# Kernel optimization log

Measured on AMD Instinct MI355X. Metric: run time of the kernel, lower is better.

Reference implementation:

```python
"""Hybrid streaming-encoder trunk: DEPTH Hymba-style parallel-head-group layers.

Each layer (pre-RMSNorm before every sub-layer, plain residual adds):
  h += 0.5 * SwiGLU_1(rmsnorm(h))                      # macaron half-step FFN
  u  = rmsnorm(h); p = u @ w_in                         # ONE combined input projection
  y  = concat[ RWKV7_group(p[:, :, :RWKV_COLS]),        # RWKV-7 time mixing, 16 heads x 64
               FoX_group(p[:, :, RWKV_COLS:]) ]         # forgetting attention, 8 heads x 128
  h += y @ w_out                                        # ONE output projection
  h += 0.5 * SwiGLU_2(rmsnorm(h))                      # macaron half-step FFN
16 learned meta tokens are prepended before layer 0 and dropped after the final RMSNorm.
Both mixers are frame-causal (a frame reads only itself and earlier frames).

Inputs: x (BATCH, SEQ, D_MODEL) float32; per-layer parameters stacked on a leading
DEPTH axis; meta_tokens (N_META, D_MODEL); final_norm (D_MODEL,).
Output: (BATCH, SEQ, D_MODEL).
"""
import jax, jax.numpy as jnp
from jax import lax

D_MODEL = 2048
BATCH = 8
SEQ = 4096
DEPTH = 4

N_META = 16
D_MIX = D_MODEL
RWKV_WIDTH = D_MIX // 2
RWKV_HEAD = 64
RWKV_HEADS = RWKV_WIDTH // RWKV_HEAD
FOX_WIDTH = D_MIX - RWKV_WIDTH
FOX_HEAD = 128
FOX_HEADS = FOX_WIDTH // FOX_HEAD
W_LORA = 64
A_LORA = 64
G_LORA = 160
RWKV_COLS = 3 * RWKV_WIDTH + W_LORA + A_LORA + G_LORA
FOX_COLS = 3 * FOX_WIDTH + FOX_HEADS
D_IN = RWKV_COLS + FOX_COLS
D_FF = ((8 * D_MODEL // 3 + 255) // 256) * 256
Q_BLOCK = 128
NORM_EPS = 1e-6
LNX_EPS = 64e-5
L2_EPS = 1e-12
NEG_INF = -1e30


def rmsnorm(x, g):
    xf = x.astype(jnp.float32)
    y = xf * lax.rsqrt(jnp.mean(xf * xf, axis=-1, keepdims=True) + NORM_EPS)
    return (y * g.astype(jnp.float32)).astype(x.dtype)


def swiglu_ffn(x, w_gu, w_down):
    gate, up = jnp.split(x @ w_gu, 2, axis=-1)
    return (jax.nn.silu(gate) * up) @ w_down


def token_shift(p, mu):
    prev = jnp.pad(p, ((0, 0), (1, 0), (0, 0)))[:, :-1]
    return p + (prev - p) * mu


def rwkv7_scan(r, w, k, v, a, b):
    """All (B, L, H, N) float32. State S (B, H, N_value, N_key):
    S_t = S_{t-1} (diag(w_t) + a_t b_t^T) + v_t k_t^T ;  y_t = S_t r_t."""
    B, L, H, N = r.shape

    def step(S, inp):
        r_t, w_t, k_t, v_t, a_t, b_t = inp
        sa = jnp.einsum('bhvk,bhk->bhv', S, a_t)
        S = (S * w_t[:, :, None, :] + sa[..., None] * b_t[:, :, None, :]
             + v_t[..., None] * k_t[:, :, None, :])
        return S, jnp.einsum('bhvk,bhk->bhv', S, r_t)

    xs = tuple(jnp.swapaxes(t, 0, 1) for t in (r, w, k, v, a, b))
    S0 = jnp.zeros((B, H, N, N), jnp.float32)
    _, ys = lax.scan(step, S0, xs)
    return jnp.swapaxes(ys, 0, 1)


def rwkv7_group(p, mu, w0, w_up, a0, a_up, g_up, k_k, k_a, r_k, lnx_w, lnx_b):
    """RWKV-7 time mixing. p: (B, L, RWKV_COLS) -> (B, L, RWKV_WIDTH)."""
    B, L, _ = p.shape
    pf = token_shift(p.astype(jnp.float32), mu)
    c1 = RWKV_WIDTH
    c2, c3 = 2 * c1, 3 * c1
    c4 = c3 + W_LORA
    c5 = c4 + A_LORA
    r, k, v = pf[..., :c1], pf[..., c1:c2], pf[..., c2:c3]
    wd, ad, gd = pf[..., c3:c4], pf[..., c4:c5], pf[..., c5:]
    w_log = -jax.nn.softplus(-(w0 + jnp.tanh(wd) @ w_up)) - 0.5
    decay = jnp.exp(-jnp.exp(w_log))
    a = jax.nn.sigmoid(a0 + ad @ a_up)
    g = jax.nn.sigmoid(gd) @ g_up

    def heads(t):
        return t.reshape(B, L, RWKV_HEADS, RWKV_HEAD)

    kk = heads(k * k_k)
    kk = kk / jnp.maximum(jnp.sqrt(jnp.sum(kk * kk, axis=-1, keepdims=True)), L2_EPS)
    k = k * (1.0 + (a - 1.0) * k_a)
    rh, kh, vh, ah = heads(r), heads(k), heads(v), heads(a)
    y = rwkv7_scan(rh, heads(decay), kh, vh, -kk, kk * ah)
    mean = jnp.mean(y, axis=-1, keepdims=True)
    var = jnp.mean(jnp.square(y - mean), axis=-1, keepdims=True)
    y = ((y - mean) * lax.rsqrt(var + LNX_EPS)).reshape(B, L, RWKV_WIDTH) * lnx_w + lnx_b
    bonus = jnp.sum(rh * kh * r_k, axis=-1, keepdims=True) * vh
    out = (y + bonus.reshape(B, L, RWKV_WIDTH)) * g
    return out.astype(p.dtype)


def fox_group(p, b_f, out_gain):
    """Forgetting attention. p: (B, L, FOX_COLS) -> (B, L, FOX_WIDTH).
    logit[t, s] = q_t.k_s / sqrt(d) + sum_{s<j<=t} log f_j,  s <= t."""
    B, L, _ = p.shape
    W = FOX_WIDTH

    def heads(t):
        return jnp.transpose(t.reshape(B, L, FOX_HEADS, FOX_HEAD), (0, 2, 1, 3))

    q, k, v = heads(p[..., :W]), heads(p[..., W:2 * W]), heads(p[..., 2 * W:3 * W])
    log_f = jax.nn.log_sigmoid((p[..., 3 * W:] + b_f).astype(jnp.float32))
    c = jnp.transpose(jnp.cumsum(log_f, axis=1), (0, 2, 1))
    n_blocks = -(-L // Q_BLOCK)
    Lp = n_blocks * Q_BLOCK
    pad4 = ((0, 0), (0, 0), (0, Lp - L), (0, 0))
    q, k, v = [jnp.pad(t, pad4) for t in (q, k, v)]
    c = jnp.pad(c, ((0, 0), (0, 0), (0, Lp - L)))
    pos = jnp.arange(Lp)
    scale = FOX_HEAD ** -0.5
    outs = []
    for i in range(n_blocks):
        q0, q1 = i * Q_BLOCK, (i + 1) * Q_BLOCK
        s = jnp.einsum('bhqd,bhkd->bhqk', q[:, :, q0:q1], k[:, :, :q1]).astype(jnp.float32) * scale
        s = s + c[:, :, q0:q1, None] - c[:, :, None, :q1]
        mask = pos[None, :q1] <= pos[q0:q1, None]
        pr = jax.nn.softmax(jnp.where(mask, s, NEG_INF), axis=-1)
        outs.append(jnp.einsum('bhqk,bhkd->bhqd', pr.astype(v.dtype), v[:, :, :q1]))
    o = jnp.concatenate(outs, axis=2)[:, :, :L]
    o = jnp.transpose(o, (0, 2, 1, 3)).reshape(B, L, W)
    return rmsnorm(o, out_gain)


def setup_inputs(seed: int = 0) -> dict:
    key = jax.random.key(seed)
    ks = jax.random.split(key, 26)
    f32 = jnp.float32

    def nrm(k, shape, s):
        return jax.random.normal(k, shape, f32) * s

    def gain(k, shape):
        return 1.0 + 0.02 * jax.random.normal(k, shape, f32)

    return {
        "x": nrm(ks[0], (BATCH, SEQ, D_MODEL), 1.0),
        "meta_tokens": nrm(ks[1], (N_META, D_MODEL), 1.0),
        "ffn1_norm": gain(ks[2], (DEPTH, D_MODEL)),
        "ffn1_w_gu": nrm(ks[3], (DEPTH, D_MODEL, 2 * D_FF), D_MODEL ** -0.5),
        "ffn1_w_down": nrm(ks[4], (DEPTH, D_FF, D_MODEL), D_FF ** -0.5),
        "mix_norm": gain(ks[5], (DEPTH, D_MODEL)),
        "w_in": nrm(ks[6], (DEPTH, D_MODEL, D_IN), D_MODEL ** -0.5),
        "rwkv_mu": jax.random.uniform(ks[7], (DEPTH, RWKV_COLS), f32),
        "rwkv_w0": jax.random.uniform(ks[8], (DEPTH, RWKV_WIDTH), f32, -2.5, 0.5),
        "rwkv_w_up": nrm(ks[9], (DEPTH, W_LORA, RWKV_WIDTH), 0.5 * W_LORA ** -0.5),
        "rwkv_a0": nrm(ks[10], (DEPTH, RWKV_WIDTH), 0.1),
        "rwkv_a_up": nrm(ks[11], (DEPTH, A_LORA, RWKV_WIDTH), 0.5 * A_LORA ** -0.5),
        "rwkv_g_up": nrm(ks[12], (DEPTH, G_LORA, RWKV_WIDTH), G_LORA ** -0.5),
        "rwkv_k_k": 0.85 + nrm(ks[13], (DEPTH, RWKV_WIDTH), 0.05),
        "rwkv_k_a": 1.0 + nrm(ks[14], (DEPTH, RWKV_WIDTH), 0.05),
        "rwkv_r_k": nrm(ks[15], (DEPTH, RWKV_HEADS, RWKV_HEAD), 0.1),
        "rwkv_lnx_w": gain(ks[16], (DEPTH, RWKV_WIDTH)),
        "rwkv_lnx_b": nrm(ks[17], (DEPTH, RWKV_WIDTH), 0.02),
        "fox_b_f": jax.random.uniform(ks[18], (DEPTH, FOX_HEADS), f32, 1.0, 5.0),
        "fox_out_norm": gain(ks[19], (DEPTH, FOX_WIDTH)),
        "w_out": nrm(ks[20], (DEPTH, D_MIX, D_MODEL), D_MIX ** -0.5),
        "ffn2_norm": gain(ks[21], (DEPTH, D_MODEL)),
        "ffn2_w_gu": nrm(ks[22], (DEPTH, D_MODEL, 2 * D_FF), D_MODEL ** -0.5),
        "ffn2_w_down": nrm(ks[23], (DEPTH, D_FF, D_MODEL), D_FF ** -0.5),
        "final_norm": gain(ks[24], (D_MODEL,)),
    }


def reference(x, meta_tokens, ffn1_norm, ffn1_w_gu, ffn1_w_down, mix_norm, w_in,
              rwkv_mu, rwkv_w0, rwkv_w_up, rwkv_a0, rwkv_a_up, rwkv_g_up, rwkv_k_k,
              rwkv_k_a, rwkv_r_k, rwkv_lnx_w, rwkv_lnx_b, fox_b_f, fox_out_norm, w_out,
              ffn2_norm, ffn2_w_gu, ffn2_w_down, final_norm):
    B = x.shape[0]
    meta = jnp.broadcast_to(meta_tokens.astype(x.dtype)[None], (B, N_META, D_MODEL))
    h = jnp.concatenate([meta, x], axis=1)
    for l in range(DEPTH):
        h = h + 0.5 * swiglu_ffn(rmsnorm(h, ffn1_norm[l]), ffn1_w_gu[l], ffn1_w_down[l])
        p = rmsnorm(h, mix_norm[l]) @ w_in[l]
        y_rwkv = rwkv7_group(p[..., :RWKV_COLS], rwkv_mu[l], rwkv_w0[l], rwkv_w_up[l],
                             rwkv_a0[l], rwkv_a_up[l], rwkv_g_up[l], rwkv_k_k[l],
                             rwkv_k_a[l], rwkv_r_k[l], rwkv_lnx_w[l], rwkv_lnx_b[l])
        y_fox = fox_group(p[..., RWKV_COLS:], fox_b_f[l], fox_out_norm[l])
        h = h + jnp.concatenate([y_rwkv, y_fox], axis=-1) @ w_out[l]
        h = h + 0.5 * swiglu_ffn(rmsnorm(h, ffn2_norm[l]), ffn2_w_gu[l], ffn2_w_down[l])
    return rmsnorm(h, final_norm)[:, N_META:]
```

## Files before the change

kernel.hip:

```cpp
#include <hip/hip_runtime.h>
#include <hip/hip_bf16.h>
#include <cstdio>
#include <cstdint>

#define LAS __attribute__((address_space(3)))
namespace cfg {
constexpr int DM = 2048, NBATCH = 8, SEQ = 4096, NMETA = 16, DEPTH = 4;
constexpr int MMAIN = NBATCH * SEQ;
constexpr int MROWS = MMAIN + 256;
constexpr int DFF = 5632, NGU = 2 * DFF;
constexpr int RW = 1024, RH = 64, RNH = 16;
constexpr int FW = 1024, FH = 128, FNH = 8;
constexpr int RWKV_COLS = 3360, DIN = 6440;
constexpr int NIN = 6656;
constexpr int PRW = 3072, PSW = 512, QKVW = 3072;
constexpr int SEQP = 4160;
constexpr float NORM_EPS = 1e-6f, LNX_EPS = 64e-5f;
constexpr int NSS = 13;
constexpr size_t al256(size_t x) { return (x + 255) & ~(size_t)255; }
constexpr size_t WS_CTL = 0;
constexpr size_t CTL_BYTES = 65536;
constexpr size_t WS_SS = WS_CTL + CTL_BYTES;
constexpr size_t SS_BYTES = al256((size_t)NSS * 8 * MROWS * 4);
constexpr size_t ZERO_BYTES = CTL_BYTES + SS_BYTES;
constexpr size_t WS_SSM = WS_SS + SS_BYTES;
constexpr size_t SSM_BYTES = (size_t)NSS * 2048 * 4;
constexpr size_t WS_HMETA = WS_SSM + SSM_BYTES;
constexpr size_t WS_HB = WS_HMETA + (size_t)256 * DM * 4;
constexpr size_t WS_Y = WS_HB + (size_t)MROWS * DM * 2;
constexpr size_t WS_OVL = WS_Y + (size_t)MROWS * DM * 2;
constexpr size_t WS_ACT = WS_OVL;
constexpr size_t WS_PR = WS_OVL;
constexpr size_t WS_PS = WS_PR + (size_t)MROWS * PRW * 2;
constexpr size_t WS_QKV = WS_PS + (size_t)MROWS * PSW * 4;
constexpr size_t OVL_A = (size_t)MROWS * DFF * 2, OVL_B = (size_t)MROWS * PRW * 2 + (size_t)MROWS * PSW * 4 + (size_t)NBATCH * SEQP * QKVW * 2;
constexpr size_t WS_W = WS_OVL + al256(OVL_A > OVL_B ? OVL_A : OVL_B);
constexpr size_t W_GU = (size_t)NGU * DM * 2, W_D = (size_t)DM * DFF * 2, W_IN = (size_t)NIN * DM * 2, W_OUT = (size_t)DM * DM * 2;
constexpr size_t WO_GU1 = 0, WO_D1 = WO_GU1 + W_GU, WO_IN = WO_D1 + W_D, WO_OUT = WO_IN + W_IN, WO_GU2 = WO_OUT + W_OUT, WO_D2 = WO_GU2 + W_GU, W_LAYER = WO_D2 + W_D;
constexpr size_t WS_END = WS_W + (size_t)DEPTH * W_LAYER;
constexpr int LDS_BYTES = 147456;
constexpr int LDS_BARW = LDS_BYTES - 16;
}
__device__ __forceinline__ int ltid() { int t = (int)threadIdx.x; asm volatile("" : "+v"(t)); return t; }
__device__ __forceinline__ int lbid() { int t = (int)blockIdx.x; asm volatile("" : "+s"(t)); return t; }
__device__ __forceinline__ int lzero() { int t = 0; asm volatile("" : "+v"(t)); return t; }
namespace pg8 {
#define PG8_LAS __attribute__((address_space(3)))
typedef unsigned short bf16_t;
typedef short bf16x8 __attribute__((ext_vector_type(8)));
typedef float f32x4 __attribute__((ext_vector_type(4)));
typedef unsigned u32x4 __attribute__((ext_vector_type(4)));
constexpr int BM = 256, BK = 64, HALF = 128, HTB = HALF * BK * 2  , STAGE_BYTES = 8 * HTB, NXCD = 8, WGM = 8;

__host__ __device__ __forceinline__ int lds_byte(int r, int c) { const int st = (r >> 4) * 2 + (c >> 5), rr = r & 15, cc = c & 31, ob = rr * 64 + cc * 2; return st * 1024 + (ob ^ (((ob >> 9) & 1) << 5)); }
__host__ __device__ __forceinline__ void stage_rc(int b, int& R, int& C) { const int st = b / 1024, sb = b % 1024, swz = sb ^ (((sb >> 9) & 1) << 5); R = (st >> 1) * 16 + swz / 64; C = (st & 1) * 32 + (swz % 64) / 2; }
__host__ __device__ __forceinline__ int perm32(int rho) { const int n = rho >> 4, i = rho & 15; return 8 * (i >> 2) + 4 * n + (i & 3); }

struct Unit { int pm, pn; };
struct Gemm { const bf16_t* A; const bf16_t* Bt; int M, N, K; };

struct StaticOrder {
    int nM, nN, nwg, G, c;
    __host__ __device__ void init(int M, int N, int G_, int c_) { nM = M / BM; nN = N / BM; nwg = nM * nN; G = G_; c = c_; }
    __host__ __device__ bool next(int i, Unit& u) const {
        const long L = (long)i * G + c; if (L >= nwg) return false;
        int wgid = (int)L; { const int q = nwg / NXCD, r = nwg % NXCD, xcd = wgid % NXCD, off = wgid / NXCD; wgid = (xcd < r ? xcd * (q + 1) : r * (q + 1) + (xcd - r) * q) + off; }
        const int nig = WGM * nN, gid = wgid / nig, fm = gid * WGM, gsz = (nM - fm) < WGM ? (nM - fm) : WGM;
        u.pm = fm + ((wgid % nig) % gsz); u.pn = (wgid % nig) / gsz; return true;
    }
    __device__ __forceinline__ void a_ready(const Unit&) const {}
    __device__ __forceinline__ void done(const Unit&) const {}
};

__device__ __forceinline__ unsigned cvt_pk_bf16(float lo, float hi) { unsigned r; asm volatile("v_cvt_pk_bf16_f32 %0, %1, %2" : "=v"(r) : "v"(lo), "v"(hi)); return r; }
typedef float f32x2 __attribute__((ext_vector_type(2)));
__device__ __forceinline__ f32x2 gelu_pk(f32x2 v) {
    const f32x2 av = __builtin_elementwise_abs(v), d = av * 0.2316418882f + 1.0f;
    f32x2 t; t.x = __builtin_amdgcn_rcpf(d.x); t.y = __builtin_amdgcn_rcpf(d.y);
    f32x2 q = t * 0.5307027145f + (-0.7265760135f); q = q * t + 0.7107068705f; q = q * t + (-0.142248368f); q = q * t + 0.127414796f; q = q * t;
    const f32x2 s = (v * v) * (-0.72134752044f);
    f32x2 e; e.x = __builtin_amdgcn_exp2f(s.x); e.y = __builtin_amdgcn_exp2f(s.y);
    const f32x2 m = v * (q * e), r = v - m;
    f32x2 o; o.x = v.x < 0.f ? m.x : r.x; o.y = v.y < 0.f ? m.y : r.y; return o;
}
__device__ __forceinline__ float rs_of(const float* ss, int row) { float s = 0.f;
#pragma unroll
    for (int t = 0; t < 8; ++t) s += ss[(size_t)t * 33024 + row];
    return __builtin_amdgcn_rsqf(s * (1.0f / 2048.0f) + 1e-6f); }
__device__ __forceinline__ float silu_f(float x) { return x * __builtin_amdgcn_rcpf(1.0f + __builtin_amdgcn_exp2f(-1.4426950408889634f * x)); }

struct EpiGU {
    static constexpr bool PERM = true, AFTER_DRAIN = false;
    bf16_t* act; const float* ss;
    __device__ __forceinline__ void operator()(const f32x4 (&acc)[2][2][4][2], const Unit& u, int wr, int wc, int fr, int fq) const {
        const int row0 = u.pm * BM + wr * 64 + fr, col0 = u.pn * 128 + wc * 32 + 8 * fq;
#pragma unroll
        for (int ai = 0; ai < 2; ++ai)
#pragma unroll
            for (int m = 0; m < 4; ++m) { const int row = row0 + ai * HALF + m * 16; const float rs = rs_of(ss, row);
                const f32x4 g0 = acc[ai][0][m][0] * rs, g1 = acc[ai][0][m][1] * rs, u0 = acc[ai][1][m][0] * rs, u1 = acc[ai][1][m][1] * rs;
                u32x4 w;
                w.x = cvt_pk_bf16(silu_f(g0[0]) * u0[0], silu_f(g0[1]) * u0[1]); w.y = cvt_pk_bf16(silu_f(g0[2]) * u0[2], silu_f(g0[3]) * u0[3]);
                w.z = cvt_pk_bf16(silu_f(g1[0]) * u1[0], silu_f(g1[1]) * u1[1]); w.w = cvt_pk_bf16(silu_f(g1[2]) * u1[2], silu_f(g1[3]) * u1[3]);
                *(u32x4*)(act + (size_t)row * 5632 + col0) = w; }
    }
};
struct EpiRes {
    static constexpr bool PERM = false, AFTER_DRAIN = false;
    float* hmain; bf16_t* hb; float* ssn; float alpha; PG8_LAS float* red;
    __device__ __forceinline__ void operator()(const f32x4 (&acc)[2][2][4][2], const Unit& u, int wr, int wc, int fr, int fq) const {
        typedef unsigned u32x2v __attribute__((ext_vector_type(2)));
        float* base = hmain + (size_t)u.pm * BM * 2048;
        bf16_t* bbase = hb + (size_t)u.pm * BM * 2048;
        const int rl0 = wr * 64 + fr; unsigned off = (unsigned)(rl0 * 2048 + u.pn * BM + wc * 32 + 4 * fq);
#pragma unroll
        for (int ai = 0; ai < 2; ++ai)
#pragma unroll
            for (int m = 0; m < 4; ++m) { const unsigned o = off + (unsigned)((ai * HALF + m * 16) * 2048); float sq = 0.f;
#pragma unroll
                for (int bj = 0; bj < 2; ++bj)
#pragma unroll
                    for (int n = 0; n < 2; ++n) { const unsigned oo = o + bj * HALF + n * 16; f32x4 hv = *(const f32x4*)(base + oo); hv = hv + acc[ai][bj][m][n] * alpha; *(f32x4*)(base + oo) = hv;
                        sq += (hv[0] * hv[0] + hv[1] * hv[1]) + (hv[2] * hv[2] + hv[3] * hv[3]);
                        u32x2v w; w.x = cvt_pk_bf16(hv[0], hv[1]); w.y = cvt_pk_bf16(hv[2], hv[3]); *(u32x2v*)(bbase + oo) = w; }
                sq += __shfl_xor(sq, 16); sq += __shfl_xor(sq, 32);
                if (fq == 0) red[(rl0 + ai * HALF + m * 16) * 4 + wc] = sq;
                asm volatile("" ::: "memory"); }
        asm volatile("s_waitcnt lgkmcnt(0)" ::: "memory"); __builtin_amdgcn_s_barrier(); asm volatile("" ::: "memory");
        if (wr == 0) { const int row = wc * 64 + fq * 16 + fr; const float s4 = (red[row * 4] + red[row * 4 + 1]) + (red[row * 4 + 2] + red[row * 4 + 3]); ssn[(size_t)u.pn * 33024 + u.pm * BM + row] = s4; }
    }
};
struct EpiP {
    static constexpr bool PERM = true, AFTER_DRAIN = false;
    bf16_t* pr; float* ps; bf16_t* qkv; const float* ss;
    __device__ __forceinline__ void operator()(const f32x4 (&acc)[2][2][4][2], const Unit& u, int wr, int wc, int fr, int fq) const {
        const int row0 = u.pm * BM + wr * 64 + fr, cl = wc * 32 + 8 * fq;
#pragma unroll
        for (int ai = 0; ai < 2; ++ai)
#pragma unroll
            for (int m = 0; m < 4; ++m) { const int row = row0 + ai * HALF + m * 16; const float rs = rs_of(ss, row);
#pragma unroll
                for (int bj = 0; bj < 2; ++bj) { const f32x4 v0 = acc[ai][bj][m][0] * rs, v1 = acc[ai][bj][m][1] * rs;
                    if (u.pn >= 12 && u.pn < 14) { float* d = ps + (size_t)row * 512 + (u.pn - 12) * 256 + bj * HALF + cl; *(f32x4*)d = v0; *(f32x4*)(d + 4) = v1; }
                    else { u32x4 w; w.x = cvt_pk_bf16(v0[0], v0[1]); w.y = cvt_pk_bf16(v0[2], v0[3]); w.z = cvt_pk_bf16(v1[0], v1[1]); w.w = cvt_pk_bf16(v1[2], v1[3]);
                        if (u.pn < 12) *(u32x4*)(pr + (size_t)row * 3072 + u.pn * 256 + bj * HALF + cl) = w;
                        else { const int c = (u.pn - 14) * 256 + bj * HALF + cl;
                            const int b = row >> 12, s = row & 4095; *(u32x4*)(qkv + ((size_t)b * 4160 + 64 + s) * 3072 + c) = w; } } } }
    }
};
template <class Epi, class Sched, bool ALIGN_EPI = false, bool SP2 = false>
__device__ __forceinline__ void gemm_phase(PG8_LAS unsigned char* lds, const Gemm g, const Sched& S, const Epi& E) {
    const int tid = ltid(), wid = __builtin_amdgcn_readfirstlane(tid >> 6), lane = tid & 63, wr = wid >> 2, wc = wid & 3, fr = lane & 15, fq = lane >> 4;
    const int K = g.K, nt = K / BK;
    unsigned voffA[2], voffB[2];
#pragma unroll
    for (int i = 0; i < 2; ++i) { int R, C; stage_rc(tid * 16 + i * 8192, R, C); const int Rb = Epi::PERM ? ((R & ~31) + perm32(R & 31)) : R;
        voffA[i] = (unsigned)(R * K + C) * 2u; voffB[i] = (unsigned)(Rb * K + C) * 2u; }
    const size_t kstep = (size_t)(BK * 2);
    const size_t hstep = (size_t)HALF * K * 2;
    const size_t tstep = 2 * hstep;
    const unsigned ldsw = (unsigned)wid * 1024u;
    const int aoff = lds_byte(wr * 64 + fr, fq * 8), boff = lds_byte(wc * 32 + fr, fq * 8);
#define PG8_SA(b, h) (((b) * 2 + (h)) * HTB)
#define PG8_SB(b, h) ((4 + (b) * 2 + (h)) * HTB)
#define PG8_STAGE(bufoff, gbase, voff) do { _Pragma("unroll") for (int _i = 0; _i < 2; ++_i) \
        __builtin_amdgcn_global_load_lds((const unsigned*)((const char*)(gbase) + (voff)[_i]), (PG8_LAS unsigned*)(lds + (bufoff) + ldsw + _i * 8192), 16, 0, 0); } while (0)
#define PG8_LDA(dst, b, h) do { _Pragma("unroll") for (int m = 0; m < 4; ++m) _Pragma("unroll") for (int k = 0; k < 2; ++k) dst[m][k] = *(const PG8_LAS bf16x8*)(lds + PG8_SA(b, h) + aoff + m * 2048 + k * 1024); } while (0)
#define PG8_LDB(dst, b, h) do { _Pragma("unroll") for (int n = 0; n < 2; ++n) _Pragma("unroll") for (int k = 0; k < 2; ++k) dst[n][k] = *(const PG8_LAS bf16x8*)(lds + PG8_SB(b, h) + boff + n * 2048 + k * 1024); } while (0)
#define PG8_MMA(ai, bj, At, Bt) do { __builtin_amdgcn_s_setprio(1); _Pragma("unroll") for (int m = 0; m < 4; ++m) _Pragma("unroll") for (int n = 0; n < 2; ++n) _Pragma("unroll") for (int k = 0; k < 2; ++k) \
        acc[ai][bj][m][n] = __builtin_amdgcn_mfma_f32_16x16x32_bf16(Bt[n][k], At[m][k], acc[ai][bj][m][n], 0, 0, 0); __builtin_amdgcn_s_setprio(0); } while (0)
#define PG8_WAIT_V(n) asm volatile("s_waitcnt vmcnt(" #n ")" ::: "memory")
#define PG8_WAIT_L(n) asm volatile("s_waitcnt lgkmcnt(" #n ")" ::: "memory")
#define PG8_BAR __builtin_amdgcn_s_barrier()
#define PG8_SCHED __builtin_amdgcn_sched_barrier(0)
    Unit cur, nxt; int ui = 0;
    if (!S.next(0, cur)) return;
    f32x4 acc[2][2][4][2];
#pragma unroll
    for (int a = 0; a < 2; ++a)
#pragma unroll
        for (int b = 0; b < 2; ++b)
#pragma unroll
            for (int m = 0; m < 4; ++m)
#pragma unroll
                for (int n = 0; n < 2; ++n) acc[a][b][m][n] = (f32x4){0.f, 0.f, 0.f, 0.f};
    bf16x8 At[4][2], B0[2][2], B1[2][2];
    const char* cA = (const char*)g.A + (size_t)cur.pm * tstep; const char* cB = (const char*)g.Bt + (size_t)cur.pn * tstep;
    S.a_ready(cur);
    if constexpr (SP2) {
        PG8_STAGE(PG8_SB(0, 0), cB, voffB); PG8_STAGE(PG8_SB(0, 1), cB + hstep, voffB); PG8_STAGE(PG8_SA(0, 0), cA, voffA); PG8_STAGE(PG8_SA(0, 1), cA + hstep, voffA);
        if (wr == 1) PG8_BAR;
        PG8_WAIT_V(2); PG8_BAR;
        PG8_STAGE(PG8_SB(1, 0), cB + kstep, voffB); PG8_STAGE(PG8_SA(1, 0), cA + kstep, voffA); PG8_STAGE(PG8_SB(1, 1), cB + hstep + kstep, voffB);
        PG8_WAIT_V(6); PG8_BAR;
    } else {
        PG8_STAGE(PG8_SB(0, 0), cB, voffB); PG8_STAGE(PG8_SA(0, 0), cA, voffA); PG8_STAGE(PG8_SB(0, 1), cB + hstep, voffB); PG8_STAGE(PG8_SA(0, 1), cA + hstep, voffA);
        if (wr == 1) PG8_BAR;
        PG8_WAIT_V(4); PG8_BAR;
        PG8_STAGE(PG8_SB(1, 0), cB + kstep, voffB); PG8_STAGE(PG8_SA(1, 0), cA + kstep, voffA); PG8_STAGE(PG8_SB(1, 1), cB + hstep + kstep, voffB);
        PG8_WAIT_V(6); PG8_BAR;
    }
    for (;;) {
        const bool has_next = S.next(ui + 1, nxt);
        const char* nA = has_next ? (const char*)g.A + (size_t)nxt.pm * tstep : cA; const char* nB = has_next ? (const char*)g.Bt + (size_t)nxt.pn * tstep : cB;
        for (int t = 0; t < nt; t += 2) {
            const bool last = (t == nt - 2);
            const char* a1 = cA + (size_t)(t + 1) * kstep;
            const char* a2 = last ? nA : cA + (size_t)(t + 2) * kstep; const char* b2 = last ? nB : cB + (size_t)(t + 2) * kstep;
            const char* a3 = a2 + kstep; const char* b3 = b2 + kstep;
            if (last && has_next) S.a_ready(nxt);
            if constexpr (SP2) {
            PG8_LDB(B0, 0, 0); PG8_LDB(B1, 0, 1); PG8_SCHED; PG8_LDA(At, 0, 0); PG8_STAGE(PG8_SA(1, 1), a1 + hstep, voffA);
            PG8_WAIT_V(8); PG8_WAIT_L(0); PG8_BAR; PG8_MMA(0, 0, At, B0); PG8_MMA(0, 1, At, B1); PG8_BAR; PG8_SCHED;
            PG8_LDA(At, 0, 1); PG8_STAGE(PG8_SB(0, 0), b2, voffB); PG8_STAGE(PG8_SB(0, 1), b2 + hstep, voffB); PG8_STAGE(PG8_SA(0, 0), a2, voffA);
            PG8_WAIT_V(8); PG8_WAIT_L(0); PG8_BAR; PG8_MMA(1, 0, At, B0); PG8_MMA(1, 1, At, B1); PG8_BAR; PG8_SCHED;
            PG8_LDB(B0, 1, 0); PG8_LDB(B1, 1, 1); PG8_SCHED; PG8_LDA(At, 1, 0); PG8_STAGE(PG8_SA(0, 1), a2 + hstep, voffA);
            PG8_WAIT_V(8); PG8_WAIT_L(0); PG8_BAR; PG8_MMA(0, 0, At, B0); PG8_MMA(0, 1, At, B1); PG8_BAR; PG8_SCHED;
            PG8_LDA(At, 1, 1); PG8_STAGE(PG8_SB(1, 0), b3, voffB); PG8_STAGE(PG8_SB(1, 1), b3 + hstep, voffB); PG8_STAGE(PG8_SA(1, 0), a3, voffA);
            PG8_WAIT_V(8); PG8_WAIT_L(0); PG8_BAR; PG8_MMA(1, 0, At, B0); PG8_MMA(1, 1, At, B1); PG8_BAR; PG8_SCHED;
            } else {
            PG8_LDB(B0, 0, 0); PG8_SCHED; PG8_LDA(At, 0, 0); PG8_STAGE(PG8_SA(1, 1), a1 + hstep, voffA);
            PG8_WAIT_L(8); PG8_BAR; PG8_WAIT_L(0); PG8_MMA(0, 0, At, B0); PG8_BAR; PG8_SCHED;
            PG8_LDB(B1, 0, 1); PG8_STAGE(PG8_SB(0, 0), b2, voffB);
            PG8_BAR; PG8_WAIT_L(0); PG8_MMA(0, 1, At, B1); PG8_BAR;
            PG8_LDA(At, 0, 1); PG8_STAGE(PG8_SA(0, 0), a2, voffA);
            PG8_BAR; PG8_WAIT_L(0); PG8_MMA(1, 0, At, B0); PG8_BAR; PG8_SCHED;
            PG8_STAGE(PG8_SB(0, 1), b2 + hstep, voffB);
            PG8_WAIT_V(6); PG8_BAR; PG8_MMA(1, 1, At, B1); PG8_BAR;
            PG8_LDB(B0, 1, 0); PG8_SCHED; PG8_LDA(At, 1, 0); PG8_STAGE(PG8_SA(0, 1), a2 + hstep, voffA);
            PG8_WAIT_L(8); PG8_BAR; PG8_WAIT_L(0); PG8_MMA(0, 0, At, B0); PG8_BAR; PG8_SCHED;
            PG8_LDB(B1, 1, 1); PG8_STAGE(PG8_SB(1, 0), b3, voffB);
            PG8_BAR; PG8_WAIT_L(0); PG8_MMA(0, 1, At, B1); PG8_BAR;
            PG8_LDA(At, 1, 1); PG8_STAGE(PG8_SA(1, 0), a3, voffA);
            PG8_BAR; PG8_WAIT_L(0); PG8_MMA(1, 0, At, B0); PG8_BAR; PG8_SCHED;
            PG8_STAGE(PG8_SB(1, 1), b3 + hstep, voffB);
            PG8_WAIT_V(6); PG8_BAR; PG8_MMA(1, 1, At, B1); PG8_BAR;
            }
        }
        if constexpr (ALIGN_EPI) { if (wr == 0) PG8_BAR; }
        if constexpr (!Epi::AFTER_DRAIN) { E(acc, cur, wr, wc, fr, fq); S.done(cur); }
        if (!has_next) break;
#pragma unroll
        for (int a = 0; a < 2; ++a)
#pragma unroll
            for (int b = 0; b < 2; ++b)
#pragma unroll
                for (int m = 0; m < 4; ++m)
#pragma unroll
                    for (int n = 0; n < 2; ++n) acc[a][b][m][n] = (f32x4){0.f, 0.f, 0.f, 0.f};
        cur = nxt; cA = nA; cB = nB; ++ui;
        if constexpr (ALIGN_EPI) { if (wr == 1) PG8_BAR; }
    }
    PG8_WAIT_V(0);
    if constexpr (!ALIGN_EPI) { if (wr == 0) PG8_BAR; }
    PG8_BAR;
    if constexpr (Epi::AFTER_DRAIN) { E.fused(acc, cur, wr, wc, fr, fq, lds, wid, lane); S.done(cur); }
#undef PG8_SA
#undef PG8_SB
#undef PG8_STAGE
#undef PG8_LDA
#undef PG8_LDB
#undef PG8_MMA
#undef PG8_WAIT_V
#undef PG8_WAIT_L
#undef PG8_BAR
#undef PG8_SCHED
}
}


#define XB_TMO      128
#define XB_XCNT(j)  (256  + 64 * (j))
#define XB_XSUB(j)  (1280 + 64 * (j))
#define XB_XGEN(j)  (2304 + 64 * (j))
#define XB_TOP      3328
#define XB_TOPGEN   3392
#define XCD_BAR_WORDS 3456
#define XB_SPIN_CAP (1u << 22)

__device__ __forceinline__ unsigned xb_ld(unsigned* p)              { return __hip_atomic_load(p, __ATOMIC_RELAXED, __HIP_MEMORY_SCOPE_AGENT); }
__device__ __forceinline__ unsigned xb_add(unsigned* p, unsigned v) { return __hip_atomic_fetch_add(p, v, __ATOMIC_RELAXED, __HIP_MEMORY_SCOPE_AGENT); }
__device__ __forceinline__ unsigned xb_xcc_id() { return (unsigned)__builtin_amdgcn_s_getreg((3 << 11) | 20) & 0xFu; }
#define XB_SPIN(cond, bar) do { unsigned _sp = 0; while (cond) { __builtin_amdgcn_s_sleep(1); \
    if ((++_sp & 255u) == 0u) { if (xb_ld(&(bar)[XB_TMO])) break; if (_sp > XB_SPIN_CAP) { atomicAdd(&(bar)[XB_TMO], 1u); break; } } } } while (0)

struct XcdBarrier {
    unsigned* bar; unsigned x;
    volatile LAS unsigned* st;
};

__device__ __forceinline__ XcdBarrier xcd_barrier_post(unsigned* bar, volatile LAS unsigned* st) {
    XcdBarrier b; b.bar = bar; b.x = xb_xcc_id(); b.st = st;
    if (threadIdx.x == 0) (void)xb_add(&bar[XB_XCNT(b.x)], 1u);
    return b;
}
__device__ __forceinline__ void xcd_barrier_complete(unsigned* bar, unsigned x, unsigned& nloc, unsigned& nx) {
    const unsigned G = gridDim.x * gridDim.y * gridDim.z;
    unsigned sum, cnt, mine, sp = 0u;
    for (;;) {
        sum = 0u; cnt = 0u; mine = 0u;
#pragma unroll
        for (unsigned j = 0; j < 16; ++j) { const unsigned c = xb_ld(&bar[XB_XCNT(j)]); sum += c; cnt += (c > 0u) ? 1u : 0u; mine = (j == x) ? c : mine; }
        if (sum == G) break;
        __builtin_amdgcn_s_sleep(1);
        if ((++sp & 255u) == 0u) { if (xb_ld(&bar[XB_TMO])) break; if (sp > XB_SPIN_CAP) { atomicAdd(&bar[XB_TMO], 1u); break; } }
    }
    nloc = mine > 0u ? mine : 1u; nx = cnt > 0u ? cnt : 1u;
}

__device__ __forceinline__ void xcd_barrier(const XcdBarrier& b) {
    asm volatile("s_waitcnt vmcnt(0)" ::: "memory");
    __syncthreads();
    if (threadIdx.x == 0) {
        unsigned* bar = b.bar;
        __builtin_amdgcn_s_waitcnt(0);
        unsigned nloc = b.st[0], nx = b.st[1];
        if (nloc == 0u) { xcd_barrier_complete(bar, b.x, nloc, nx); b.st[0] = nloc; b.st[1] = nx; }
        const unsigned old = xb_add(&bar[XB_XSUB(b.x)], 1u);
        const unsigned gen = old / nloc;
        if (old + 1u == (gen + 1u) * nloc) {
            __builtin_amdgcn_fence(__ATOMIC_RELEASE, "agent");
            asm volatile("s_waitcnt vmcnt(0)" ::: "memory");
            const unsigned og = xb_add(&bar[XB_TOP], 1u);
            const unsigned tg = og / nx;
            if (og + 1u == (tg + 1u) * nx) xb_add(&bar[XB_TOPGEN], 1u);
            else XB_SPIN(xb_ld(&bar[XB_TOPGEN]) == tg, bar);
            __builtin_amdgcn_fence(__ATOMIC_ACQUIRE, "agent");
            xb_add(&bar[XB_XGEN(b.x)], 1u);
            asm volatile("s_waitcnt vmcnt(0)" ::: "memory");
        } else {
            XB_SPIN(xb_ld(&bar[XB_XGEN(b.x)]) == gen, bar);
            __builtin_amdgcn_fence(__ATOMIC_ACQUIRE, "agent");
            asm volatile("s_waitcnt vmcnt(0)" ::: "memory");
        }
    }
    __syncthreads();
}


typedef unsigned short bf16_t;
typedef float f32x4 __attribute__((ext_vector_type(4)));
typedef unsigned u32x4 __attribute__((ext_vector_type(4)));
typedef unsigned u32x2 __attribute__((ext_vector_type(2)));
struct Params { const float* in[25]; float* out; unsigned char* ws; int ph_lo, ph_hi; };
#define CAS __attribute__((address_space(4)))
typedef const CAS Params* PP;
__device__ __forceinline__ PP launder(PP p) { asm volatile("" : "+s"(p)); return p; }
enum { I_X = 0, I_META, I_F1N, I_F1GU, I_F1D, I_MIXN, I_WIN, I_MU, I_W0, I_WUP, I_A0, I_AUP, I_GUP, I_KK, I_KA, I_RK, I_LNW, I_LNB, I_BF, I_FON, I_WOUT, I_F2N, I_F2GU, I_F2D, I_FINN };

typedef float f32x2_t __attribute__((ext_vector_type(2))); typedef __bf16 bf16x2v_t __attribute__((ext_vector_type(2)));
__device__ __forceinline__ unsigned pk_bf16(float lo, float hi) { f32x2_t v = {lo, hi}; bf16x2v_t b = __builtin_convertvector(v, bf16x2v_t); return __builtin_bit_cast(unsigned, b); }
__device__ __forceinline__ float bf2f(bf16_t b) { return __uint_as_float(((unsigned)b) << 16); }
__device__ __forceinline__ float wave_sum(float v) {
#pragma unroll
    for (int o = 32; o >= 1; o >>= 1) v += __shfl_xor(v, o);
    return v; }
__device__ __forceinline__ float wave_max(float v) {
#pragma unroll
    for (int o = 32; o >= 1; o >>= 1) v = fmaxf(v, __shfl_xor(v, o));
    return v; }
__device__ __forceinline__ float sigmoid_f(float x) { return __builtin_amdgcn_rcpf(1.0f + __expf(-x)); }

__device__ __forceinline__ void convert_tile(const float* __restrict__ src, bf16_t* __restrict__ dst, const float* __restrict__ gain, int K, int Nsrc, int kind, int tk, int tn, LAS float* T) {
    const int tid = ltid();
    {
        const int nl = (tid & 15) * 4, np = tn * 64 + nl; int sc;
        if (kind == 1) { const int pn = np >> 8, bj = (np >> 7) & 1, i = np & 127; sc = bj * cfg::DFF + pn * 128 + i; }
        else if (kind == 2) { sc = np < 3360 ? np : (np < 3368 ? 6432 + (np - 3360) : (np < 3584 ? -1 : 3360 + (np - 3584))); }
        else sc = np;
#pragma unroll
        for (int i = 0; i < 2; ++i) { const int kl = (tid >> 4) + 32 * i, k = tk * 64 + kl;
            f32x4 v = (f32x4){0.f, 0.f, 0.f, 0.f};
            if (sc >= 0) v = *(const f32x4*)(src + (size_t)k * Nsrc + sc);
            float g = 1.f; if (kind == 1 || kind == 2) g = gain[k]; else if (kind == 3) g = (k >= 1024) ? gain[k - 1024] : 1.f;
            T[kl * 65 + nl] = v[0] * g; T[kl * 65 + nl + 1] = v[1] * g; T[kl * 65 + nl + 2] = v[2] * g; T[kl * 65 + nl + 3] = v[3] * g; }
    }
    __syncthreads();
    {
        const int nl = tid >> 3, k8 = (tid & 7) * 8; u32x4 w;
        w.x = pk_bf16(T[(k8 + 0) * 65 + nl], T[(k8 + 1) * 65 + nl]); w.y = pk_bf16(T[(k8 + 2) * 65 + nl], T[(k8 + 3) * 65 + nl]);
        w.z = pk_bf16(T[(k8 + 4) * 65 + nl], T[(k8 + 5) * 65 + nl]); w.w = pk_bf16(T[(k8 + 6) * 65 + nl], T[(k8 + 7) * 65 + nl]);
        *(u32x4*)(dst + (size_t)(tn * 64 + nl) * K + tk * 64 + k8) = w;
    }
    __syncthreads();
}
__device__ __forceinline__ void phase_convert(PP P, LAS unsigned char* lds) {
    using namespace cfg;
    LAS float* T = (LAS float*)lds;
    constexpr int T_GU = (DM / 64) * (NGU / 64), T_D = (DFF / 64) * (DM / 64), T_IN = (DM / 64) * (NIN / 64), T_OUT = (DM / 64) * (DM / 64);
    constexpr int T_LAYER = 2 * T_GU + 2 * T_D + T_IN + T_OUT;
    for (int t = lbid(); t < DEPTH * T_LAYER; t += gridDim.x) {
        const int l = t / T_LAYER; int r = t - l * T_LAYER;
        bf16_t* wl = (bf16_t*)(P->ws + WS_W + (size_t)l * W_LAYER);
        const float* src; bf16_t* dst; const float* gain = nullptr; int K, Nsrc, kind, ntn;
        if (r < T_GU) { src = P->in[I_F1GU] + (size_t)l * DM * NGU; dst = (bf16_t*)((unsigned char*)wl + WO_GU1); gain = P->in[I_F1N] + l * DM; K = DM; Nsrc = NGU; kind = 1; ntn = NGU / 64; }
        else if ((r -= T_GU) < T_D) { src = P->in[I_F1D] + (size_t)l * DFF * DM; dst = (bf16_t*)((unsigned char*)wl + WO_D1); K = DFF; Nsrc = DM; kind = 0; ntn = DM / 64; }
        else if ((r -= T_D) < T_IN) { src = P->in[I_WIN] + (size_t)l * DM * DIN; dst = (bf16_t*)((unsigned char*)wl + WO_IN); gain = P->in[I_MIXN] + l * DM; K = DM; Nsrc = DIN; kind = 2; ntn = NIN / 64; }
        else if ((r -= T_IN) < T_OUT) { src = P->in[I_WOUT] + (size_t)l * DM * DM; dst = (bf16_t*)((unsigned char*)wl + WO_OUT); gain = P->in[I_FON] + l * FW; K = DM; Nsrc = DM; kind = 3; ntn = DM / 64; }
        else if ((r -= T_OUT) < T_GU) { src = P->in[I_F2GU] + (size_t)l * DM * NGU; dst = (bf16_t*)((unsigned char*)wl + WO_GU2); gain = P->in[I_F2N] + l * DM; K = DM; Nsrc = NGU; kind = 1; ntn = NGU / 64; }
        else { r -= T_GU; src = P->in[I_F2D] + (size_t)l * DFF * DM; dst = (bf16_t*)((unsigned char*)wl + WO_D2); K = DFF; Nsrc = DM; kind = 0; ntn = DM / 64; }
        convert_tile(src, dst, gain, K, Nsrc, kind, r / ntn, r % ntn, T);
    }
}
__device__ __forceinline__ void phase_init(PP P) {
    using namespace cfg;
    const int lane = ltid() & 63, gw = lbid() * 8 + (ltid() >> 6), nw = gridDim.x * 8;
    float* hmeta = (float*)(P->ws + WS_HMETA); bf16_t* hb = (bf16_t*)(P->ws + WS_HB); float* ss0 = (float*)(P->ws + WS_SS);
    for (int row = gw; row < MROWS; row += nw) {
        const float* s = row < MMAIN ? P->in[I_X] + (size_t)row * DM : P->in[I_META] + (size_t)(row - MMAIN) * DM;
        float* d = row < MMAIN ? P->out + (size_t)row * DM : hmeta + (size_t)(row - MMAIN) * DM;
        float sq = 0.f;
#pragma unroll
        for (int i = 0; i < 8; ++i) { f32x4 v = (f32x4){0.f, 0.f, 0.f, 0.f}; if (row < MMAIN + NMETA) v = *(const f32x4*)(s + i * 256 + lane * 4);
            *(f32x4*)(d + i * 256 + lane * 4) = v; sq += (v[0] * v[0] + v[1] * v[1]) + (v[2] * v[2] + v[3] * v[3]);
            u32x2 w; w.x = pk_bf16(v[0], v[1]); w.y = pk_bf16(v[2], v[3]); *(u32x2*)(hb + (size_t)row * DM + i * 256 + lane * 4) = w; }
        sq = wave_sum(sq);
        if (lane < 8) ss0[(size_t)lane * MROWS + row] = lane == 0 ? sq : 0.f;
        if (row >= MMAIN && row < MMAIN + NMETA) { float* ssm0 = (float*)(P->ws + WS_SSM); ssm0[lane * 16 + (row - MMAIN)] = lane == 0 ? sq : 0.f; ssm0[(64 + lane) * 16 + (row - MMAIN)] = 0.f; }
    }
}
__device__ __forceinline__ void phase_foxnorm(PP P) {
    using namespace cfg;
    const int lane = ltid() & 63, gw = lbid() * 8 + (ltid() >> 6), nw = gridDim.x * 8;
    bf16_t* y = (bf16_t*)(P->ws + WS_Y);
    for (int row = gw; row < MMAIN + NMETA; row += nw) {
        bf16_t* p = y + (size_t)row * DM + 1024 + lane * 16;
        u32x4 a = *(const u32x4*)p, b = *(const u32x4*)(p + 8); float v[16];
#pragma unroll
        for (int i = 0; i < 4; ++i) { v[2 * i] = __uint_as_float(a[i] << 16); v[2 * i + 1] = __uint_as_float(a[i] & 0xffff0000u); v[8 + 2 * i] = __uint_as_float(b[i] << 16); v[8 + 2 * i + 1] = __uint_as_float(b[i] & 0xffff0000u); }
        float sq = 0.f;
#pragma unroll
        for (int i = 0; i < 16; ++i) sq += v[i] * v[i];
        sq = wave_sum(sq); const float rs = __builtin_amdgcn_rsqf(sq * (1.0f / 1024.0f) + NORM_EPS);
#pragma unroll
        for (int i = 0; i < 4; ++i) { a[i] = pk_bf16(v[2 * i] * rs, v[2 * i + 1] * rs); b[i] = pk_bf16(v[8 + 2 * i] * rs, v[8 + 2 * i + 1] * rs); }
        *(u32x4*)p = a; *(u32x4*)(p + 8) = b;
    }
}
__device__ __forceinline__ void phase_final(PP P) {
    using namespace cfg;
    const int lane = ltid() & 63, gw = lbid() * 8 + (ltid() >> 6), nw = gridDim.x * 8;
    const float* g = P->in[I_FINN];
    for (int row = gw; row < MMAIN; row += nw) {
        float* d = P->out + (size_t)row * DM; f32x4 v[8]; float sq = 0.f;
#pragma unroll
        for (int i = 0; i < 8; ++i) { v[i] = *(const f32x4*)(d + i * 256 + lane * 4); sq += (v[i][0] * v[i][0] + v[i][1] * v[i][1]) + (v[i][2] * v[i][2] + v[i][3] * v[i][3]); }
        sq = wave_sum(sq); const float rs = __builtin_amdgcn_rsqf(sq * (1.0f / 2048.0f) + NORM_EPS);
#pragma unroll
        for (int i = 0; i < 8; ++i) { const f32x4 gv = *(const f32x4*)(g + i * 256 + lane * 4); *(f32x4*)(d + i * 256 + lane * 4) = v[i] * rs * gv; }
    }
}

__device__ __forceinline__ void rwkv_simple(PP P, int l, int b, int h, LAS unsigned char* lds) {
    using namespace cfg;
    const int tid = ltid(), lane = tid & 63, wave = tid >> 6;
    LAS bf16_t* WUP = (LAS bf16_t*)lds; LAS bf16_t* AUP = WUP + 4096; LAS bf16_t* GUP = AUP + 4096;
    LAS float* RAW = (LAS float*)(lds + 36864); LAS float* LX = RAW + 17 * 480; LAS float* Rm = LX + 16 * 288;
    LAS float* Wm = Rm + 1024; LAS float* KPm = Wm + 1024; LAS float* Vm = KPm + 1024; LAS float* Am = Vm + 1024; LAS float* Bm = Am + 1024; LAS float* Gm = Bm + 1024;
    LAS float* BON = Gm + 1024; LAS float* YR = BON + 16;
    const bf16_t* PR = (const bf16_t*)(P->ws + WS_PR); const float* PS = (const float*)(P->ws + WS_PS); bf16_t* Y = (bf16_t*)(P->ws + WS_Y);
    const float* mu = P->in[I_MU] + l * RWKV_COLS;
    for (int e = tid; e < 64 * 64; e += 512) { const int i = e >> 6, j = e & 63;
        WUP[e] = (bf16_t)(pk_bf16(P->in[I_WUP][((size_t)l * 64 + i) * RW + h * 64 + j], 0.f) & 0xffffu);
        AUP[e] = (bf16_t)(pk_bf16(P->in[I_AUP][((size_t)l * 64 + i) * RW + h * 64 + j], 0.f) & 0xffffu); }
    for (int e = tid; e < 160 * 64; e += 512) { const int i = e >> 6, j = e & 63; GUP[e] = (bf16_t)(pk_bf16(P->in[I_GUP][((size_t)l * 160 + i) * RW + h * 64 + j], 0.f) & 0xffffu); }
    for (int e = tid; e < 480; e += 512) RAW[e] = 0.f;
    const int hj = h * 64 + lane;
    const float w0 = P->in[I_W0][l * RW + hj], a0 = P->in[I_A0][l * RW + hj], kkw = P->in[I_KK][l * RW + hj], kaw = P->in[I_KA][l * RW + hj], rkw = P->in[I_RK][l * RW + hj];
    const float lnw = P->in[I_LNW][l * RW + hj], lnb = P->in[I_LNB][l * RW + hj];
    const float mur = mu[hj], muk = mu[1024 + hj], muv = mu[2048 + hj];
    float S[16];
#pragma unroll
    for (int j = 0; j < 16; ++j) S[j] = 0.f;
    __syncthreads();
    for (int c = 0; c < 257; ++c) {
        const int row0 = (c == 0) ? MMAIN : b * SEQ + (c - 1) * 16;
        for (int e = tid; e < 16 * 480; e += 512) { const int t = e / 480, cc = e - t * 480; const int row = row0 + t; float v;
            if (cc < 192) v = bf2f(PR[(size_t)row * PRW + (cc >> 6) * 1024 + h * 64 + (cc & 63)]); else v = PS[(size_t)row * PSW + (cc - 192)];
            RAW[(t + 1) * 480 + cc] = v; }
        __syncthreads();
        for (int e = tid; e < 16 * 288; e += 512) { const int t = e / 288, i = e - t * 288; const float cur = RAW[(t + 1) * 480 + 192 + i], prv = RAW[t * 480 + 192 + i];
            const float x = cur + (prv - cur) * mu[3072 + i];
            LX[e] = i < 64 ? tanhf(x) : (i < 128 ? x : sigmoid_f(x)); }
        __syncthreads();
#pragma unroll 1
        for (int rep = 0; rep < 2; ++rep) { const int t = wave + 8 * rep;
            float aw = w0, aa = a0, ag = 0.f;
            for (int i = 0; i < 64; ++i) { aw += LX[t * 288 + i] * bf2f(WUP[i * 64 + lane]); aa += LX[t * 288 + 64 + i] * bf2f(AUP[i * 64 + lane]); }
            for (int i = 0; i < 160; ++i) ag += LX[t * 288 + 128 + i] * bf2f(GUP[i * 64 + lane]);
            const float sp = (aw < 0.f ? -aw : 0.f) + log1pf(__expf(-fabsf(aw)));
            const float dec = __expf(-__expf(-sp - 0.5f));
            const float alr = sigmoid_f(aa);
            const float rc = RAW[(t + 1) * 480 + lane], rp = RAW[t * 480 + lane]; const float r = rc + (rp - rc) * mur;
            const float kc = RAW[(t + 1) * 480 + 64 + lane], kp = RAW[t * 480 + 64 + lane]; const float k = kc + (kp - kc) * muk;
            const float vc = RAW[(t + 1) * 480 + 128 + lane], vp = RAW[t * 480 + 128 + lane]; const float v = vc + (vp - vc) * muv;
            const float kkr = k * kkw; const float nrm = sqrtf(wave_sum(kkr * kkr)); const float kk = kkr / fmaxf(nrm, 1e-12f);
            const float kmod = k * (1.0f + (alr - 1.0f) * kaw);
            const float bon = wave_sum(r * kmod * rkw);
            Rm[t * 64 + lane] = r; Wm[t * 64 + lane] = dec; KPm[t * 64 + lane] = kmod; Vm[t * 64 + lane] = v; Am[t * 64 + lane] = -kk; Bm[t * 64 + lane] = kk * alr; Gm[t * 64 + lane] = ag;
            if (lane == 0) BON[t] = bon; }
        __syncthreads();
        for (int e = tid; e < 480; e += 512) RAW[e] = RAW[16 * 480 + e];
        if (wave < 4) { const int vrow = 16 * wave + (lane & 15), q = lane >> 4;
#pragma unroll 1
            for (int t = 0; t < 16; ++t) { float a[16], w[16], bb[16], kk[16], rr[16];
#pragma unroll
                for (int g = 0; g < 4; ++g) { const f32x4 av = *(const LAS f32x4*)(Am + t * 64 + 16 * q + 4 * g), wv = *(const LAS f32x4*)(Wm + t * 64 + 16 * q + 4 * g), bv = *(const LAS f32x4*)(Bm + t * 64 + 16 * q + 4 * g),
                        kv = *(const LAS f32x4*)(KPm + t * 64 + 16 * q + 4 * g), rv = *(const LAS f32x4*)(Rm + t * 64 + 16 * q + 4 * g);
#pragma unroll
                    for (int i = 0; i < 4; ++i) { a[4 * g + i] = av[i]; w[4 * g + i] = wv[i]; bb[4 * g + i] = bv[i]; kk[4 * g + i] = kv[i]; rr[4 * g + i] = rv[i]; } }
                float sa = 0.f;
#pragma unroll
                for (int j = 0; j < 16; ++j) sa += S[j] * a[j];
                sa += __shfl_xor(sa, 16); sa += __shfl_xor(sa, 32);
                const float vv = Vm[t * 64 + vrow]; float y = 0.f;
#pragma unroll
                for (int j = 0; j < 16; ++j) { S[j] = S[j] * w[j] + (sa * bb[j] + vv * kk[j]); y += S[j] * rr[j]; }
                y += __shfl_xor(y, 16); y += __shfl_xor(y, 32);
                if (q == 0) YR[t * 64 + vrow] = y; } }
        __syncthreads();
        if (c > 0 || b == 0) {
#pragma unroll 1
            for (int rep = 0; rep < 2; ++rep) { const int t = wave + 8 * rep; const float yv = YR[t * 64 + lane];
                const float mean = wave_sum(yv) * (1.0f / 64.0f); const float d = yv - mean; const float var = wave_sum(d * d) * (1.0f / 64.0f);
                const float yn = d * __builtin_amdgcn_rsqf(var + LNX_EPS) * lnw + lnb;
                const float o = (yn + BON[t] * Vm[t * 64 + lane]) * Gm[t * 64 + lane];
                Y[(size_t)(row0 + t) * DM + hj] = (bf16_t)(pk_bf16(o, 0.f) & 0xffffu); } }
        __syncthreads();
    }
}

typedef short bf16x8_t __attribute__((ext_vector_type(8)));
typedef short bf16x4_t __attribute__((ext_vector_type(4)));
namespace rk {
constexpr int RAWF0 = 0, RAWF1 = 18432, RAWH0 = 36864, RAWH1 = 43008, LXB = 49152, RS = 58368, KS = 62464, VS = 66560, KKN = 70656, ATP = 74752, RTP = 76800, BTP = 78848, KTP = 80896,
              BHT = 82944, KHT = 84992, VT = 87040, GT = 89088, AAK = 89344, RB = 89856, RKM = 90368, TINV = 90880, GG = 91392, YR = 95488, BONP = 99584, LDS_END = 99840;
}
template <int CTRL> __device__ __forceinline__ float dpp_f(float v) { return __builtin_bit_cast(float, __builtin_amdgcn_update_dpp(0, __builtin_bit_cast(int, v), CTRL, 0xf, 0xf, true)); }
__device__ __forceinline__ float row_sum16(float v) { v += dpp_f<0xB1>(v); v += dpp_f<0x4E>(v); v += dpp_f<0x141>(v); v += dpp_f<0x140>(v); return v; }
__device__ __forceinline__ float rdlane(float v, int l) { return __builtin_bit_cast(float, __builtin_amdgcn_readlane(__builtin_bit_cast(int, v), l)); }
__device__ __forceinline__ float wave_sum_dpp(float v) { v = row_sum16(v); return (rdlane(v, 0) + rdlane(v, 16)) + (rdlane(v, 32) + rdlane(v, 48)); }
#define RK_BAR() do { asm volatile("s_waitcnt lgkmcnt(0)" ::: "memory"); __builtin_amdgcn_s_barrier(); asm volatile("" ::: "memory"); } while (0)
__device__ __forceinline__ bf16_t bf1(float x) { return (bf16_t)(pk_bf16(x, 0.f) & 0xffffu); }
__device__ __forceinline__ bf16x4_t pack4(float a, float b, float c, float d) { u32x2 w; w.x = pk_bf16(a, b); w.y = pk_bf16(c, d); return __builtin_bit_cast(bf16x4_t, w); }
__device__ __forceinline__ float fast_sigmoid(float x) { return __builtin_amdgcn_rcpf(1.0f + __expf(-x)); }
__device__ __forceinline__ float fast_tanh(float x) { return 1.0f - 2.0f * __builtin_amdgcn_rcpf(__expf(2.0f * x) + 1.0f); }

__device__ __forceinline__ void rwkv_chunked(PP P, int l, int b, int h, LAS unsigned char* lds) {
    using namespace cfg;
    const int tid = ltid(), lane = tid & 63, wave = __builtin_amdgcn_readfirstlane(tid >> 6), n = lane & 15, g = lane >> 4;
    const bf16_t* PR = (const bf16_t*)(P->ws + WS_PR); const float* PS = (const float*)(P->ws + WS_PS); bf16_t* Y = (bf16_t*)(P->ws + WS_Y);
    const float* mu = P->in[I_MU] + l * RWKV_COLS;
    LAS float* RSm = (LAS float*)(lds + rk::RS); LAS float* KSm = (LAS float*)(lds + rk::KS); LAS float* VSm = (LAS float*)(lds + rk::VS); LAS float* KKNm = (LAS float*)(lds + rk::KKN);
    LAS bf16_t* LXB = (LAS bf16_t*)(lds + rk::LXB);
    LAS bf16_t* ATp = (LAS bf16_t*)(lds + rk::ATP); LAS bf16_t* RTp = (LAS bf16_t*)(lds + rk::RTP); LAS bf16_t* BTp = (LAS bf16_t*)(lds + rk::BTP); LAS bf16_t* KTp = (LAS bf16_t*)(lds + rk::KTP);
    LAS bf16_t* BHt = (LAS bf16_t*)(lds + rk::BHT); LAS bf16_t* KHt = (LAS bf16_t*)(lds + rk::KHT); LAS bf16_t* Vt = (LAS bf16_t*)(lds + rk::VT);
    LAS float* GTm = (LAS float*)(lds + rk::GT);
    LAS bf16_t* AAKm = (LAS bf16_t*)(lds + rk::AAK); LAS bf16_t* RBm = (LAS bf16_t*)(lds + rk::RB); LAS bf16_t* RKm = (LAS bf16_t*)(lds + rk::RKM); LAS bf16_t* TINVm = (LAS bf16_t*)(lds + rk::TINV);
    LAS float* Gm = (LAS float*)(lds + rk::GG); LAS float* YRm = (LAS float*)(lds + rk::YR); LAS float* BONP = (LAS float*)(lds + rk::BONP);
    const int hj = h * 64 + lane;
    const float mur = mu[hj], muk = mu[1024 + hj], muv = mu[2048 + hj], kkw = P->in[I_KK][l * RW + hj], lnw = P->in[I_LNW][l * RW + hj], lnb = P->in[I_LNB][l * RW + hj];
    float mul[5];
#pragma unroll
    for (int q = 0; q < 5; ++q) mul[q] = (lane + 64 * q < 288) ? mu[3072 + lane + 64 * q] : 0.f;
    const int kw = wave & 3, key = 16 * kw + n, hk = h * 64 + key;
    const float w0k = P->in[I_W0][l * RW + hk], a0k = P->in[I_A0][l * RW + hk], kak = P->in[I_KA][l * RW + hk], rkk = P->in[I_RK][l * RW + hk];
    const int pp = 32 * (key >> 5) + 8 * ((key >> 2) & 3) + 4 * ((key >> 4) & 1) + (key & 3);
    bf16x8_t fA[2], fB[5];
    {
        const float* wu = P->in[I_WUP] + (size_t)l * 64 * RW + hk; const float* au = P->in[I_AUP] + (size_t)l * 64 * RW + hk; const float* gu = P->in[I_GUP] + (size_t)l * 160 * RW + hk;
#pragma unroll
        for (int s = 0; s < 5; ++s) { float v[8], u[8];
#pragma unroll
            for (int j = 0; j < 8; ++j) { const int k = 32 * s + 8 * g + j; v[j] = (wave < 4) ? (s < 2 ? au[(size_t)k * RW] : 0.f) : gu[(size_t)k * RW]; u[j] = (wave < 4 && s < 2) ? wu[(size_t)k * RW] : 0.f; }
            u32x4 w; w.x = pk_bf16(v[0], v[1]); w.y = pk_bf16(v[2], v[3]); w.z = pk_bf16(v[4], v[5]); w.w = pk_bf16(v[6], v[7]); fB[s] = __builtin_bit_cast(bf16x8_t, w);
            if (s < 2) { u32x4 x; x.x = pk_bf16(u[0], u[1]); x.y = pk_bf16(u[2], u[3]); x.z = pk_bf16(u[4], u[5]); x.w = pk_bf16(u[6], u[7]); fA[s] = __builtin_bit_cast(bf16x8_t, x); } }
    }
    f32x4 ST[4];
#pragma unroll
    for (int kb = 0; kb < 4; ++kb) ST[kb] = (f32x4){0.f, 0.f, 0.f, 0.f};
#define RK_DMA(c_, fbuf_, hbuf_) do { const int row0_ = ((c_) == 0) ? MMAIN : b * SEQ + ((c_) - 1) * 16; \
        _Pragma("unroll") for (int i_ = 0; i_ < 3; ++i_) { const int wp_ = wave + 8 * i_; if (wp_ < 18) { const int x_ = wp_ * 64 + lane; \
            __builtin_amdgcn_global_load_lds((const unsigned*)(PS + (size_t)(row0_ + x_ / 72) * PSW + (x_ % 72) * 4), (LAS unsigned*)(lds + (fbuf_) + wp_ * 1024), 16, 0, 0); } } \
        if (wave < 6) { const int y_ = wave * 64 + lane; \
            __builtin_amdgcn_global_load_lds((const unsigned*)(PR + (size_t)(row0_ + y_ / 24) * PRW + ((y_ % 24) >> 3) * 1024 + h * 64 + (y_ & 7) * 8), (LAS unsigned*)(lds + (hbuf_) + wave * 1024), 16, 0, 0); } } while (0)
    RK_DMA(0, rk::RAWF0, rk::RAWH0);
    for (int e = tid; e < 288; e += 512) ((LAS float*)(lds + rk::RAWF1))[15 * 288 + e] = 0.f;
    for (int e = tid; e < 96; e += 512) ((LAS unsigned*)(lds + rk::RAWH1))[15 * 96 + e] = 0u;
    asm volatile("s_waitcnt vmcnt(0)" ::: "memory");
    RK_BAR();
#pragma unroll 1
    for (int c = 0; c < 257; ++c) {
        const int row0 = (c == 0) ? MMAIN : b * SEQ + (c - 1) * 16;
        LAS const float* curF = (LAS const float*)(lds + ((c & 1) ? rk::RAWF1 : rk::RAWF0)); LAS const float* othF = (LAS const float*)(lds + ((c & 1) ? rk::RAWF0 : rk::RAWF1));
        LAS const bf16_t* curH = (LAS const bf16_t*)(lds + ((c & 1) ? rk::RAWH1 : rk::RAWH0)); LAS const bf16_t* othH = (LAS const bf16_t*)(lds + ((c & 1) ? rk::RAWH0 : rk::RAWH1));
#pragma unroll
        for (int rep = 0; rep < 2; ++rep) { const int t = wave + 8 * rep;
            LAS const float* ctF = curF + t * 288; LAS const float* ptF = (t == 0) ? othF + 15 * 288 : curF + (t - 1) * 288;
            LAS const bf16_t* ctH = curH + t * 192; LAS const bf16_t* ptH = (t == 0) ? othH + 15 * 192 : curH + (t - 1) * 192;
            const float rc = bf2f(ctH[lane]), kc = bf2f(ctH[64 + lane]), vc = bf2f(ctH[128 + lane]);
            const float rs = rc + (bf2f(ptH[lane]) - rc) * mur, ks = kc + (bf2f(ptH[64 + lane]) - kc) * muk, vs = vc + (bf2f(ptH[128 + lane]) - vc) * muv;
            RSm[t * 64 + lane] = rs; KSm[t * 64 + lane] = ks; VSm[t * 64 + lane] = vs;
            const float kkr = ks * kkw; const float n2 = wave_sum_dpp(kkr * kkr); KKNm[t * 64 + lane] = kkr * __builtin_amdgcn_rsqf(fmaxf(n2, 1e-24f));
#pragma unroll
            for (int q = 0; q < 5; ++q) { const int i = lane + 64 * q; if (i < 288) { const float xc = ctF[i]; const float x = xc + (ptF[i] - xc) * mul[q];
                    LXB[t * 288 + i] = bf1(q == 0 ? fast_tanh(x) : (q == 1 ? x : fast_sigmoid(x))); } } }
        RK_BAR();
        if (c + 1 < 257) { if (c & 1) RK_DMA(c + 1, rk::RAWF0, rk::RAWH0); else RK_DMA(c + 1, rk::RAWF1, rk::RAWH1); }
        if (wave < 4) {
            f32x4 accW = (f32x4){0.f, 0.f, 0.f, 0.f}, accA = accW;
#pragma unroll
            for (int s = 0; s < 2; ++s) { const bf16x8_t aw = *(const LAS bf16x8_t*)(LXB + n * 288 + 32 * s + 8 * g), aa = *(const LAS bf16x8_t*)(LXB + n * 288 + 64 + 32 * s + 8 * g);
                accW = __builtin_amdgcn_mfma_f32_16x16x32_bf16(aw, fA[s], accW, 0, 0, 0); accA = __builtin_amdgcn_mfma_f32_16x16x32_bf16(aa, fB[s], accA, 0, 0, 0); }
            float lw[4], alr[4], pfx[4];
#pragma unroll
            for (int r = 0; r < 4; ++r) { lw[r] = -0.6065306597126334f * fast_sigmoid(accW[r] + w0k); alr[r] = fast_sigmoid(accA[r] + a0k); }
            pfx[0] = lw[0]; pfx[1] = pfx[0] + lw[1]; pfx[2] = pfx[1] + lw[2]; pfx[3] = pfx[2] + lw[3];
            const float t0 = __shfl(pfx[3], n), t1 = __shfl(pfx[3], n + 16), t2 = __shfl(pfx[3], n + 32), t3 = __shfl(pfx[3], n + 48);
            const float base = (g > 0 ? t0 : 0.f) + (g > 1 ? t1 : 0.f) + (g > 2 ? t2 : 0.f), lamT = (t0 + t1) + (t2 + t3);
            float bh[4], kh[4], bon[4], epos[4];
            const float eb = __expf(base), eT = __expf(lamT);
#pragma unroll
            for (int r = 0; r < 4; ++r) epos[r] = __expf(base + pfx[r]);
#pragma unroll
            for (int r = 0; r < 4; ++r) { const int t = 4 * g + r;
                const float e_pos = epos[r], e_neg = __builtin_amdgcn_rcpf(epos[r]), e_prev = (r == 0) ? eb : epos[r > 0 ? r - 1 : 0], e_hat = eT * e_neg;
                const float rs = RSm[t * 64 + key], ks = KSm[t * 64 + key], kk = KKNm[t * 64 + key];
                const float kmod = ks * (1.0f + (alr[r] - 1.0f) * kak), bb = kk * alr[r];
                ATp[t * 64 + pp] = bf1(-kk * e_prev); RTp[t * 64 + pp] = bf1(rs * e_pos); BTp[t * 64 + pp] = bf1(bb * e_neg); KTp[t * 64 + pp] = bf1(kmod * e_neg);
                bh[r] = bb * e_hat; kh[r] = kmod * e_hat; bon[r] = rs * kmod * rkk; }
            *(LAS bf16x4_t*)(BHt + key * 16 + 4 * g) = pack4(bh[0], bh[1], bh[2], bh[3]); *(LAS bf16x4_t*)(KHt + key * 16 + 4 * g) = pack4(kh[0], kh[1], kh[2], kh[3]);
#pragma unroll
            for (int r = 0; r < 4; ++r) { const float x = row_sum16(bon[r]); if (n == 0) BONP[kw * 16 + 4 * g + r] = x; }
            if (g == 0) GTm[key] = eT;
        } else {
            f32x4 accG = (f32x4){0.f, 0.f, 0.f, 0.f};
#pragma unroll
            for (int s = 0; s < 5; ++s) { const bf16x8_t ag = *(const LAS bf16x8_t*)(LXB + n * 288 + 128 + 32 * s + 8 * g); accG = __builtin_amdgcn_mfma_f32_16x16x32_bf16(ag, fB[s], accG, 0, 0, 0); }
#pragma unroll
            for (int r = 0; r < 4; ++r) Gm[(4 * g + r) * 64 + key] = accG[r];
            *(LAS bf16x4_t*)(Vt + key * 16 + 4 * g) = pack4(VSm[(4 * g) * 64 + key], VSm[(4 * g + 1) * 64 + key], VSm[(4 * g + 2) * 64 + key], VSm[(4 * g + 3) * 64 + key]);
        }
        RK_BAR();
        if (wave < 4) {
            LAS const bf16_t* X = (wave < 2) ? ATp : RTp; LAS const bf16_t* Yi = (wave & 1) ? KTp : BTp;
            f32x4 acc = (f32x4){0.f, 0.f, 0.f, 0.f};
#pragma unroll
            for (int s = 0; s < 2; ++s) { const bf16x8_t xa = *(const LAS bf16x8_t*)(X + n * 64 + 32 * s + 8 * g), yb = *(const LAS bf16x8_t*)(Yi + n * 64 + 32 * s + 8 * g);
                acc = __builtin_amdgcn_mfma_f32_16x16x32_bf16(xa, yb, acc, 0, 0, 0); }
            float mv[4];
#pragma unroll
            for (int r = 0; r < 4; ++r) { const int t = 4 * g + r; const bool keep = (wave < 2) ? (n < t) : (n <= t); mv[r] = keep ? acc[r] : 0.f;
                if (wave == 1) AAKm[t * 16 + n] = bf1(mv[r]); else if (wave == 2) RBm[t * 16 + n] = bf1(mv[r]); else if (wave == 3) RKm[t * 16 + n] = bf1(mv[r]); }
            if (wave == 0) {
                float Tc[16];
#pragma unroll
                for (int t = 0; t < 16; ++t) { float val = (t == n) ? 1.0f : 0.0f;
#pragma unroll
                    for (int i = 0; i < t; ++i) val += rdlane(mv[t & 3], i + 16 * (t >> 2)) * Tc[i];
                    Tc[t] = val; }
                if (g == 0) {
#pragma unroll
                    for (int t = 0; t < 16; ++t) TINVm[t * 16 + n] = bf1(Tc[t]); }
            }
        }
        RK_BAR();
        if (wave < 4) {
            bf16x8_t sb[2];
#pragma unroll
            for (int s = 0; s < 2; ++s) { u32x4 w; w.x = pk_bf16(ST[2 * s][0], ST[2 * s][1]); w.y = pk_bf16(ST[2 * s][2], ST[2 * s][3]); w.z = pk_bf16(ST[2 * s + 1][0], ST[2 * s + 1][1]); w.w = pk_bf16(ST[2 * s + 1][2], ST[2 * s + 1][3]);
                sb[s] = __builtin_bit_cast(bf16x8_t, w); }
            const bf16x4_t vfr = *(const LAS bf16x4_t*)(Vt + key * 16 + 4 * g);
            f32x4 W1 = (f32x4){0.f, 0.f, 0.f, 0.f}, Yc = W1;
#pragma unroll
            for (int s = 0; s < 2; ++s) { const bf16x8_t af = *(const LAS bf16x8_t*)(ATp + n * 64 + 32 * s + 8 * g), rf = *(const LAS bf16x8_t*)(RTp + n * 64 + 32 * s + 8 * g);
                W1 = __builtin_amdgcn_mfma_f32_16x16x32_bf16(af, sb[s], W1, 0, 0, 0); Yc = __builtin_amdgcn_mfma_f32_16x16x32_bf16(rf, sb[s], Yc, 0, 0, 0); }
            W1 = __builtin_amdgcn_mfma_f32_16x16x16bf16_1k(*(const LAS bf16x4_t*)(AAKm + n * 16 + 4 * g), vfr, W1, 0, 0, 0);
            const bf16x4_t w1f = pack4(W1[0], W1[1], W1[2], W1[3]);
            f32x4 U = __builtin_amdgcn_mfma_f32_16x16x16bf16_1k(*(const LAS bf16x4_t*)(TINVm + n * 16 + 4 * g), w1f, (f32x4){0.f, 0.f, 0.f, 0.f}, 0, 0, 0);
            const bf16x4_t uf = pack4(U[0], U[1], U[2], U[3]);
            Yc = __builtin_amdgcn_mfma_f32_16x16x16bf16_1k(*(const LAS bf16x4_t*)(RBm + n * 16 + 4 * g), uf, Yc, 0, 0, 0);
            Yc = __builtin_amdgcn_mfma_f32_16x16x16bf16_1k(*(const LAS bf16x4_t*)(RKm + n * 16 + 4 * g), vfr, Yc, 0, 0, 0);
#pragma unroll
            for (int r = 0; r < 4; ++r) YRm[(4 * g + r) * 64 + key] = Yc[r];
#pragma unroll
            for (int kb = 0; kb < 4; ++kb) { const f32x4 gt = *(const LAS f32x4*)(GTm + 16 * kb + 4 * g); f32x4 a = ST[kb] * gt;
                a = __builtin_amdgcn_mfma_f32_16x16x16bf16_1k(*(const LAS bf16x4_t*)(BHt + (16 * kb + n) * 16 + 4 * g), uf, a, 0, 0, 0);
                a = __builtin_amdgcn_mfma_f32_16x16x16bf16_1k(*(const LAS bf16x4_t*)(KHt + (16 * kb + n) * 16 + 4 * g), vfr, a, 0, 0, 0);
                ST[kb] = a; }
        }
        RK_BAR();
        if (c > 0 || b == 0) {
#pragma unroll
            for (int rep = 0; rep < 2; ++rep) { const int t = wave + 8 * rep; const float yv = YRm[t * 64 + lane];
                const float mean = wave_sum_dpp(yv) * (1.0f / 64.0f); const float d = yv - mean; const float var = wave_sum_dpp(d * d) * (1.0f / 64.0f);
                const float yn = d * __builtin_amdgcn_rsqf(var + LNX_EPS) * lnw + lnb;
                const float bonus = (BONP[t] + BONP[16 + t]) + (BONP[32 + t] + BONP[48 + t]);
                const float o = (yn + bonus * VSm[t * 64 + lane]) * Gm[t * 64 + lane];
                Y[(size_t)(row0 + t) * DM + hj] = bf1(o); } }
        asm volatile("s_waitcnt vmcnt(0)" ::: "memory");
        RK_BAR();
    }
#undef RK_DMA
}

__device__ __forceinline__ f32x4 sk_dot(const bf16_t* a, const bf16_t* b, int nsteps) {
    f32x4 acc = (f32x4){0.f, 0.f, 0.f, 0.f};
#pragma unroll 4
    for (int s = 0; s < nsteps; ++s) { const bf16x8_t av = *(const bf16x8_t*)(a + 32 * s), bv = *(const bf16x8_t*)(b + 32 * s); acc = __builtin_amdgcn_mfma_f32_16x16x32_bf16(av, bv, acc, 0, 0, 0); }
    return acc; }
__device__ __forceinline__ void meta_rs(const float* ssm, int lane, float (&rs)[4]) {
    const int row = lane & 15, part = lane >> 4; float s = 0.f;
#pragma unroll 8
    for (int i = 0; i < 32; ++i) s += ssm[(part + 4 * i) * 16 + row];
    s = s + __shfl_xor(s, 16); s = s + __shfl_xor(s, 32);
    const float rv = __builtin_amdgcn_rsqf(s * (1.0f / 2048.0f) + 1e-6f);
#pragma unroll
    for (int r = 0; r < 4; ++r) rs[r] = __shfl(rv, 4 * part + r); }
#define SK_HEAD const int tid = ltid(), lane = tid & 63, wave = __builtin_amdgcn_readfirstlane(tid >> 6), n = lane & 15, g = lane >> 4, kq = wave & 3, ti = lbid() + 256 * (wave >> 2); LAS f32x4* part = (LAS f32x4*)lds;
#define SK_COMBINE(dst, slot) do { dst = (part[((wave) * 2 + (slot)) * 64 + lane] + part[((wave + 1) * 2 + (slot)) * 64 + lane]) + (part[((wave + 2) * 2 + (slot)) * 64 + lane] + part[((wave + 3) * 2 + (slot)) * 64 + lane]); } while (0)
__device__ __forceinline__ void skinny_gu(const bf16_t* hb, const bf16_t* Bt, const float* ssm, bf16_t* act, LAS unsigned char* lds) {
    using namespace cfg; SK_HEAD
    if (ti < DFF / 16) { const int c0 = 16 * ti, brow = (c0 >> 7) * 256 + (c0 & 127) + n; const bf16_t* a = hb + (size_t)(MMAIN + n) * DM + 512 * kq + 8 * g;
        part[(wave * 2) * 64 + lane] = sk_dot(a, Bt + (size_t)brow * DM + 512 * kq + 8 * g, 16); part[(wave * 2 + 1) * 64 + lane] = sk_dot(a, Bt + (size_t)(brow + 128) * DM + 512 * kq + 8 * g, 16); }
    __syncthreads();
    if (ti < DFF / 16 && kq == 0) { f32x4 gt, up; SK_COMBINE(gt, 0); SK_COMBINE(up, 1); float rs[4]; meta_rs(ssm, lane, rs);
#pragma unroll
        for (int r = 0; r < 4; ++r) { const float gv = gt[r] * rs[r], uv = up[r] * rs[r]; act[(size_t)(MMAIN + 4 * g + r) * DFF + 16 * ti + n] = bf1(gv * __builtin_amdgcn_rcpf(1.0f + __builtin_amdgcn_exp2f(-1.4426950408889634f * gv)) * uv); } }
    __syncthreads();
}
__device__ __forceinline__ void skinny_res(const bf16_t* A16, int K, const bf16_t* Bt, float* hmeta, bf16_t* hb, float* ssm_out, float alpha, LAS unsigned char* lds) {
    using namespace cfg; SK_HEAD
    const int kqs = K / 4;
    if (ti < DM / 16) part[(wave * 2) * 64 + lane] = sk_dot(A16 + (size_t)n * K + kqs * kq + 8 * g, Bt + (size_t)(16 * ti + n) * K + kqs * kq + 8 * g, kqs / 32);
    __syncthreads();
    if (ti < DM / 16 && kq == 0) { f32x4 acc; SK_COMBINE(acc, 0);
#pragma unroll
        for (int r = 0; r < 4; ++r) { const int m = 4 * g + r, col = 16 * ti + n; const float hv = hmeta[m * DM + col] + alpha * acc[r]; hmeta[m * DM + col] = hv; hb[(size_t)(MMAIN + m) * DM + col] = bf1(hv);
            const float sq = row_sum16(hv * hv); if (n == 0) ssm_out[ti * 16 + m] = sq; } }
    __syncthreads();
}
__device__ __forceinline__ void skinny_p(const bf16_t* hb, const bf16_t* Bt, const float* ssm, bf16_t* pr, float* ps, bf16_t* qkv, LAS unsigned char* lds) {
    using namespace cfg; SK_HEAD
    if (ti < NIN / 16) part[(wave * 2) * 64 + lane] = sk_dot(hb + (size_t)(MMAIN + n) * DM + 512 * kq + 8 * g, Bt + (size_t)(16 * ti + n) * DM + 512 * kq + 8 * g, 16);
    __syncthreads();
    if (ti < NIN / 16 && kq == 0) { f32x4 acc; SK_COMBINE(acc, 0); float rs[4]; meta_rs(ssm, lane, rs); const int np = 16 * ti + n;
#pragma unroll
        for (int r = 0; r < 4; ++r) { const int m = 4 * g + r; const float v = acc[r] * rs[r];
            if (np < 3072) pr[(size_t)(MMAIN + m) * PRW + np] = bf1(v);
            else if (np < 3584) ps[(size_t)(MMAIN + m) * PSW + (np - 3072)] = v;
            else { const bf16_t w = bf1(v);
#pragma unroll
                for (int b = 0; b < NBATCH; ++b) qkv[((size_t)b * SEQP + 48 + m) * QKVW + (np - 3584)] = w; } } }
    __syncthreads();
}
#undef SK_HEAD
#undef SK_COMBINE

namespace fox {
constexpr int D = 128, NW = 8, QBLK = 32, KVBLK = 64, QB = NW * QBLK;
constexpr int LDQ = cfg::QKVW, LDK = cfg::QKVW, LDO = cfg::DM;
constexpr float SCALE = 0.08838834764831845f, THR = 8.f;
constexpr bool WSKIP = false;
constexpr int SHM_V = KVBLK * D * 2, SHM_K = KVBLK * D * 2;
constexpr int ATT_LDS = 2 * SHM_V + 2 * SHM_K + NW * 64 * 4;
constexpr int BIAS_OFF = ATT_LDS;
constexpr int SCAN_OFF = BIAS_OFF + cfg::SEQP * 4;

using bf16 = __hip_bfloat16;
typedef short bf16x8 __attribute__((ext_vector_type(8)));
typedef short s16x4 __attribute__((ext_vector_type(4)));
typedef float f32x16 __attribute__((ext_vector_type(16)));
typedef float f32x4 __attribute__((ext_vector_type(4)));
typedef unsigned u32x4 __attribute__((ext_vector_type(4)));
template <class A, class Bt> struct same_t { static constexpr bool v = false; };
template <class A> struct same_t<A, A> { static constexpr bool v = true; };

#define KSWZ(row, colB) ((row) * 256 + ((colB) ^ (((row) & 7) << 4)))
#define SBAR() __builtin_amdgcn_sched_barrier(0)
__device__ __forceinline__ int v_st(int k, int c) { const int kk = (k & ~0xC) | ((k & 4) << 1) | ((k & 8) >> 1); return ((kk >> 3) * 4 + (c >> 5)) * 512 + ((kk & 7) * 32 + (c & 31)) * 2; }
__device__ __forceinline__ int v_rd_base(int lane) { return ((lane & 3) << 3) | (((lane >> 2) & 3) << 6) | (((lane >> 4) & 1) << 5) | (((lane >> 5) & 1) << 8); }
constexpr int v_rd_off(int d0, int ks, int half) { return d0 * 512 + ks * 4096 + half * 2048; }
__device__ __forceinline__ int crow(int r, int hi) { return (r & 3) + 8 * (r >> 2) + 4 * hi; }
__device__ __forceinline__ unsigned cvtpk(float lo, float hi) {
    unsigned r; asm volatile("v_cvt_pk_bf16_f32 %0, %1, %2" : "=v"(r) : "v"(lo), "v"(hi)); return r;
}
__device__ __forceinline__ bf16x8 pack8(f32x4 a, f32x4 b) {
    u32x4 w = {cvtpk(a[0], a[1]), cvtpk(a[2], a[3]), cvtpk(b[0], b[1]), cvtpk(b[2], b[3])};
    return *reinterpret_cast<bf16x8*>(&w);
}
template <class T> __device__ __forceinline__ bf16x8 load8(const T* p) {
    if constexpr (same_t<T, float>::v) { return pack8(*(const f32x4*)p, *(const f32x4*)(p + 4)); }
    else { return *reinterpret_cast<const bf16x8*>(p); }
}
__device__ __forceinline__ void mask_tile(f32x16& p0, f32x16& p1, int dq, unsigned W) {
    const float NEG = -__builtin_inff();
#pragma unroll
    for (int r = 0; r < 16; ++r) {
        const int c = (r & 3) + 8 * (r >> 2);
        if ((unsigned)(dq - c) >= W) p0[r] = NEG;
        if ((unsigned)(dq - c - 32) >= W) p1[r] = NEG;
    }
}
__device__ __forceinline__ void partialSM(f32x16& p0, f32x16& p1, float& m_reg, float& mn, float& alpha) {
    float pmax = p0[0]; for (int r = 1; r < 16; ++r) pmax = fmaxf(pmax, p0[r]); for (int r = 0; r < 16; ++r) pmax = fmaxf(pmax, p1[r]);
    { auto rr = __builtin_amdgcn_permlane32_swap(__float_as_uint(pmax), __float_as_uint(pmax), false, false);
      pmax = fmaxf(__uint_as_float(rr[0]), __uint_as_float(rr[1])); }
    constexpr float C2 = 1.4426950408889634f * SCALE;
    if (__builtin_expect(__all((pmax - m_reg) * SCALE <= THR), 1)) { mn = m_reg; alpha = 1.f; }
    else { mn = fmaxf(m_reg, pmax); alpha = __builtin_amdgcn_exp2f((m_reg - mn) * C2); m_reg = mn; }
    const float mnL = -mn * C2;
    for (int r = 0; r < 16; ++r) p0[r] = fmaf(p0[r], C2, mnL); for (int r = 0; r < 16; ++r) p1[r] = fmaf(p1[r], C2, mnL);
    for (int r = 0; r < 16; ++r) p0[r] = __builtin_amdgcn_exp2f(p0[r]);
}
__device__ __forceinline__ void finishSM(f32x16& p0, f32x16& p1, float alpha, float& l_reg, bf16x8& pa0, bf16x8& pa1, bf16x8& pa2, bf16x8& pa3) {
    for (int r = 0; r < 16; ++r) p1[r] = __builtin_amdgcn_exp2f(p1[r]);
    float ps = 0; for (int r = 0; r < 16; ++r) ps += p0[r]; for (int r = 0; r < 16; ++r) ps += p1[r];
    { auto rr = __builtin_amdgcn_permlane32_swap(__float_as_uint(ps), __float_as_uint(ps), false, false);
      ps = __uint_as_float(rr[0]) + __uint_as_float(rr[1]); }
    l_reg = l_reg * alpha + ps;
#define PK4(P, B_, OUT) do { unsigned a0 = cvtpk(P[B_+0], P[B_+1]), a1 = cvtpk(P[B_+2], P[B_+3]);                          \
        unsigned b0 = cvtpk(P[B_+4], P[B_+5]), b1 = cvtpk(P[B_+6], P[B_+7]);                                             \
        auto r0 = __builtin_amdgcn_permlane32_swap(a0, b0, false, false); auto r1 = __builtin_amdgcn_permlane32_swap(a1, b1, false, false); \
        u32x4 w = {r0[0], r1[0], r0[1], r1[1]}; OUT = *reinterpret_cast<bf16x8*>(&w); } while (0)
    PK4(p0, 0, pa0); PK4(p0, 8, pa1); PK4(p1, 0, pa2); PK4(p1, 8, pa3);
#undef PK4
}
template <int KB, bool SK>
__device__ __forceinline__ void qkt(f32x16& p0, f32x16& p1, const char* K_lds, int r32, int hi, const bf16x8* qr, bool act, const float* bias_t) {
    if (SK && !act) { const float NEG = -__builtin_inff();
#pragma unroll
        for (int r = 0; r < 16; ++r) { p0[r] = NEG; p1[r] = NEG; } return; }
    {
#pragma unroll
        for (int g_ = 0; g_ < 4; ++g_) { const f32x4 b0_ = *(const f32x4*)(bias_t + 8 * g_ + 4 * hi); const f32x4 b1_ = *(const f32x4*)(bias_t + 32 + 8 * g_ + 4 * hi);
            p0[4 * g_] = b0_[0]; p0[4 * g_ + 1] = b0_[1]; p0[4 * g_ + 2] = b0_[2]; p0[4 * g_ + 3] = b0_[3];
            p1[4 * g_] = b1_[0]; p1[4 * g_ + 1] = b1_[1]; p1[4 * g_ + 2] = b1_[2]; p1[4 * g_ + 3] = b1_[3]; } }
    const char* kb[4];
#pragma unroll
    for (int dd = 0; dd < 4; ++dd) kb[dd] = K_lds + KB * SHM_K + KSWZ(r32, (dd * 16 + hi * 8) * 2);
#pragma unroll
    for (int d0 = 0; d0 < 8; ++d0) { const char* a = kb[d0 & 3] + (d0 >> 2) * 128;
        bf16x8 b0 = *reinterpret_cast<const bf16x8*>(a);
        bf16x8 b1 = *reinterpret_cast<const bf16x8*>(a + 32 * 256);
        p0 = __builtin_amdgcn_mfma_f32_32x32x16_bf16(b0, qr[d0], p0, 0, 0, 0);
        p1 = __builtin_amdgcn_mfma_f32_32x32x16_bf16(b1, qr[d0], p1, 0, 0, 0); }
}
template <int VB, bool SK>
__device__ __forceinline__ void pv_tile(f32x16* o, int vb0, bf16x8 pa0, bf16x8 pa1, bf16x8 pa2, bf16x8 pa3, bool act) {
    if (SK && !act) return;
#define TRRD(dst, off) asm volatile("ds_read_b64_tr_b16 %0, %1 offset:%2" : "=&v"(dst) : "v"(vb0), "i"(off) : "memory")
#define PV_D0(d0) do { s16x4 l0, l1, l2, l3, h0, h1, h2, h3; constexpr int b_ = VB * SHM_V + v_rd_off(d0, 0, 0);     \
        TRRD(l0, b_); TRRD(h0, b_ + 2048); TRRD(l1, b_ + 4096); TRRD(h1, b_ + 6144); TRRD(l2, b_ + 8192); TRRD(h2, b_ + 10240); TRRD(l3, b_ + 12288); TRRD(h3, b_ + 14336); \
        asm volatile("s_waitcnt lgkmcnt(0)" ::: "memory"); SBAR();                 \
        o[d0] = __builtin_amdgcn_mfma_f32_32x32x16_bf16(pa0, (bf16x8){l0[0], l0[1], l0[2], l0[3], h0[0], h0[1], h0[2], h0[3]}, o[d0], 0, 0, 0);   \
        o[d0] = __builtin_amdgcn_mfma_f32_32x32x16_bf16(pa1, (bf16x8){l1[0], l1[1], l1[2], l1[3], h1[0], h1[1], h1[2], h1[3]}, o[d0], 0, 0, 0);   \
        o[d0] = __builtin_amdgcn_mfma_f32_32x32x16_bf16(pa2, (bf16x8){l2[0], l2[1], l2[2], l2[3], h2[0], h2[1], h2[2], h2[3]}, o[d0], 0, 0, 0);   \
        o[d0] = __builtin_amdgcn_mfma_f32_32x32x16_bf16(pa3, (bf16x8){l3[0], l3[1], l3[2], l3[3], h3[0], h3[1], h3[2], h3[3]}, o[d0], 0, 0, 0); } while (0)
    PV_D0(0); PV_D0(1); PV_D0(2); PV_D0(3);
#undef PV_D0
#undef TRRD
}

template <class TIn, class TOut> struct BlockRef { const TIn* Q; const TIn* K; const TIn* V; TOut* O; int P0; };
template <class TIn> struct Seam {
    bf16x8 qr[8];
    bf16x8 st_v0, st_v1, st_k0, st_k1; f32x4 sf0, sf1, sf2, sf3;
    f32x4 tq[16];
};
__device__ __forceinline__ int swa_jlo(int P0, int W) { const int lowk = P0 - W + 1; return lowk > 0 ? lowk / KVBLK : 0; }
#define ROW(p, k0, rr) ((p) + (size_t)((k0) + (rr)) * LDK + sc)
#define VMW() asm volatile("s_waitcnt vmcnt(0)" ::: "memory")
#define VMWN(n) asm volatile("s_waitcnt vmcnt(%0)" :: "i"(n) : "memory")
#define SLOAD_H(Kp, Vp, k0) do { S.st_v0 = load8<TIn>(ROW(Vp, k0, sr)); S.st_v1 = load8<TIn>(ROW(Vp, k0, 32 + sr));              \
                         S.st_k0 = load8<TIn>(ROW(Kp, k0, sr)); S.st_k1 = load8<TIn>(ROW(Kp, k0, 32 + sr)); } while (0)
#define SWRITE_HK(bf) do { *(bf16x8*)(K_lds + (bf) * SHM_K + kws) = S.st_k0; *(bf16x8*)(K_lds + (bf) * SHM_K + kws + 32 * 256) = S.st_k1; } while (0)
#define SWRITE_HV(bf) do { *(bf16x8*)(V_lds + (bf) * SHM_V + vst0) = S.st_v0; *(bf16x8*)(V_lds + (bf) * SHM_V + vst1) = S.st_v1; } while (0)
#define SWRITE_H(bf) do { SWRITE_HV(bf); SWRITE_HK(bf); } while (0)
#define SLOAD_F(p, k0) do { S.sf0 = *(const f32x4*)ROW(p, k0, sr); S.sf1 = *(const f32x4*)(ROW(p, k0, sr) + 4);                \
                            S.sf2 = *(const f32x4*)ROW(p, k0, 32 + sr); S.sf3 = *(const f32x4*)(ROW(p, k0, 32 + sr) + 4); } while (0)
#define SWRITE_KF(bf) do { *(bf16x8*)(K_lds + (bf) * SHM_K + kws) = pack8(S.sf0, S.sf1); *(bf16x8*)(K_lds + (bf) * SHM_K + kws + 32 * 256) = pack8(S.sf2, S.sf3); } while (0)
#define SWRITE_VF(bf) do { *(bf16x8*)(V_lds + (bf) * SHM_V + vst0) = pack8(S.sf0, S.sf1); *(bf16x8*)(V_lds + (bf) * SHM_V + vst1) = pack8(S.sf2, S.sf3); } while (0)
template <class TIn, class TOut>
__device__ __forceinline__ void causal_swa_prime(const BlockRef<TIn, TOut>& cur, int W, char* lds, Seam<TIn>& S) {
    constexpr bool F32 = same_t<TIn, float>::v;
    const int tid = ltid(), wid = __builtin_amdgcn_readfirstlane(tid >> 6), lane = tid & 63, r32 = lane & 31, hi = lane >> 5;
    const int sr = tid >> 4, sc = (tid & 15) * 8, kws = KSWZ(sr, sc * 2); char* K_lds = lds + 2 * SHM_V;
    const int kb0 = swa_jlo(cur.P0, W) * KVBLK;
    for (int d0 = 0; d0 < 8; ++d0) S.qr[d0] = load8<TIn>(cur.Q + (size_t)(wid * QBLK + r32) * LDQ + d0 * 16 + hi * 8);
    if constexpr (F32) { SLOAD_F((const float*)cur.K, kb0); VMW(); SWRITE_KF(0); SBAR(); SLOAD_F((const float*)cur.V, kb0); }
    else { SLOAD_H(cur.K, cur.V, kb0); VMW(); SWRITE_HK(0); }
    __syncthreads();
}
template <class TIn, class TOut>
__device__ __forceinline__ void causal_swa_block(const BlockRef<TIn, TOut>& cur, const BlockRef<TIn, TOut>& nxt, int skv, int W, char* lds, Seam<TIn>& S, const float* bias_l) {
    constexpr bool F32 = same_t<TIn, float>::v;
    const int tid = ltid(), wid = __builtin_amdgcn_readfirstlane(tid >> 6), lane = tid & 63, r32 = lane & 31, hi = lane >> 5;
    const int j_lo = swa_jlo(cur.P0, W);
    int j_hi = (cur.P0 + QB - 1) / KVBLK + 1; if (j_hi > skv / KVBLK) j_hi = skv / KVBLK;
    const int NT = j_hi - j_lo;
    const int kbn = swa_jlo(nxt.P0, W) * KVBLK;
    const int qlo = cur.P0 + wid * QBLK, qm = qlo + r32 - 4 * hi;
    char* V_lds = lds; char* K_lds = lds + 2 * SHM_V;
    float* ws = (float*)(lds + 2 * SHM_V + 2 * SHM_K) + wid * 64; float* li_l = ws, * al_l = ws + 32;
    float m_reg = -1e30f, l_reg = 0; f32x16 o[4] = {};
    const int sr = tid >> 4, sc = (tid & 15) * 8, vst0 = v_st(sr, sc), vst1 = v_st(32 + sr, sc), kws = KSWZ(sr, sc * 2);
    const int vb0 = (int)(uintptr_t)V_lds + v_rd_base(lane);
    const TIn* Kh = cur.K; const TIn* Vh = cur.V;
#define RESC(a) do { if (__any((a) < 1.f)) { if (hi == 0) al_l[r32] = (a); asm volatile("s_waitcnt lgkmcnt(0)" ::: "memory");              \
                     for (int d_ = 0; d_ < 4; ++d_) for (int r = 0; r < 16; ++r) o[d_][r] *= al_l[crow(r, hi)]; } } while (0)
#define KBASE(t) ((j_lo + (t)) * KVBLK)
#define ACT(t) (KBASE(t) <= qlo + QBLK - 1 && KBASE(t) + KVBLK - 1 >= qlo - W + 1)
#define MASKT(P0_, P1_, t) do { const int kb_ = KBASE(t); if ((!SK || ACT(t)) && (kb_ + KVBLK - 1 > qlo || kb_ <= qlo + QBLK - 1 - W)) mask_tile(P0_, P1_, qm - kb_, (unsigned)W); } while (0)
    constexpr int NQL = F32 ? 16 : 8;
    constexpr bool SK = WSKIP && !F32;
#define SEAM_K0() do { VMWN(NQL); if constexpr (F32) { SWRITE_KF(0); SBAR(); SLOAD_F((const float*)nxt.V, kbn); } else { SWRITE_HK(0); } SBAR(); } while (0)
    f32x16 pA0, pA1, pB0, pB1; float mnA, mnB, alA, alB; bf16x8 pa0, pa1, pa2, pa3;
    if constexpr (F32) { VMW(); SWRITE_VF(0); SBAR(); } else { SWRITE_HV(0); SBAR(); }
    if (NT > 1) { if constexpr (F32) SLOAD_F((const float*)Kh, KBASE(1)); else SLOAD_H(Kh, Vh, KBASE(1)); }
    SBAR(); qkt<0, SK>(pA0, pA1, K_lds, r32, hi, S.qr, ACT(0), bias_l + KBASE(0));
    if constexpr (F32) { if (NT > 1) { VMW(); SWRITE_KF(1); SBAR(); SLOAD_F((const float*)Vh, KBASE(1)); } }
    MASKT(pA0, pA1, 0); partialSM(pA0, pA1, m_reg, mnA, alA);
    if (NT > 1) { VMW(); if constexpr (F32) { SWRITE_VF(1); SBAR(); if (NT > 2) SLOAD_F((const float*)Kh, KBASE(2)); } else SWRITE_H(1); }
    __syncthreads();
#define HALF_STEP(PX0, PX1, mnX, alX, PY0, PY1, alY, t, KB, VB, SB) do {                                                      \
        SBAR(); qkt<KB, SK>(PX0, PX1, K_lds, r32, hi, S.qr, ACT(t), bias_l + KBASE(t));                                             \
        finishSM(PY0, PY1, alY, l_reg, pa0, pa1, pa2, pa3); SBAR();                                                           \
        if ((t) + 1 < NT) { if constexpr (F32) { VMW(); SWRITE_KF(SB); SBAR(); SLOAD_F((const float*)Vh, KBASE((t) + 1)); }  \
                            else { SLOAD_H(Kh, Vh, KBASE((t) + 1)); } SBAR(); }                                               \
        pv_tile<VB, SK>(o, vb0, pa0, pa1, pa2, pa3, ACT((t) - 1)); MASKT(PX0, PX1, (t)); partialSM(PX0, PX1, m_reg, mnX, alX);                                        \
        __syncthreads();                                                                                                      \
        if ((t) + 1 < NT) { VMW(); if constexpr (F32) { SWRITE_VF(SB); SBAR(); if ((t) + 2 < NT) SLOAD_F((const float*)Kh, KBASE((t) + 2)); } \
                            else { SWRITE_H(SB); } }                                                                          \
        RESC(alX); __syncthreads(); } while (0)
    for (int t = 1; t + 1 < NT; t += 2) {
        HALF_STEP(pB0, pB1, mnB, alB, pA0, pA1, alA, t, 1, 0, 0);
        HALF_STEP(pA0, pA1, mnA, alA, pB0, pB1, alB, t + 1, 0, 1, 1);
    }
    const bool even = (NT & 1) == 0;
    if (even) { SBAR(); qkt<1, SK>(pB0, pB1, K_lds, r32, hi, S.qr, ACT(NT - 1), bias_l + KBASE(NT - 1)); SBAR(); }
#define QROW(e) (nxt.Q + (size_t)(wid * QBLK + r32) * LDQ + ((e) >> 1) * 16 + hi * 8 + ((e) & 1) * 4)
    if constexpr (F32) { SLOAD_F((const float*)nxt.K, kbn); SBAR();
#pragma unroll
        for (int e = 0; e < 8; ++e) S.tq[e] = *(const f32x4*)QROW(e); }
    else { SLOAD_H(nxt.K, nxt.V, kbn); SBAR();
#pragma unroll
        for (int d0 = 0; d0 < 8; ++d0) S.qr[d0] = load8<TIn>(nxt.Q + (size_t)(wid * QBLK + r32) * LDQ + d0 * 16 + hi * 8); }
    SBAR();
    finishSM(pA0, pA1, alA, l_reg, pa0, pa1, pa2, pa3); SBAR();
    if constexpr (F32) {
#pragma unroll
        for (int e = 8; e < 16; ++e) S.tq[e] = *(const f32x4*)QROW(e); SBAR(); }
#undef QROW
    pv_tile<0, SK>(o, vb0, pa0, pa1, pa2, pa3, ACT(even ? NT - 2 : NT - 1));
    if (even) { MASKT(pB0, pB1, NT - 1); partialSM(pB0, pB1, m_reg, mnB, alB); __syncthreads(); RESC(alB);
        finishSM(pB0, pB1, alB, l_reg, pa0, pa1, pa2, pa3); SBAR(); pv_tile<1, SK>(o, vb0, pa0, pa1, pa2, pa3, ACT(NT - 1)); }
    SBAR(); SEAM_K0();
    if (hi == 0) li_l[r32] = l_reg; asm volatile("s_waitcnt lgkmcnt(0)" ::: "memory");
    float rli[16];
#pragma unroll
    for (int r = 0; r < 16; ++r) rli[r] = __builtin_amdgcn_rcpf(li_l[crow(r, hi)]);
    TOut* Ow = cur.O + (size_t)(wid * QBLK) * LDO;
#pragma unroll
    for (int r = 0; r < 16; ++r) { const int orow = crow(r, hi);
#pragma unroll
        for (int d0 = 0; d0 < 4; ++d0) { const float v = o[d0][r] * rli[r];
            if constexpr (same_t<TOut, float>::v) { Ow[(size_t)orow * LDO + d0 * 32 + r32] = v; }
            else { const float vn = __shfl_xor(v, 1);
                   if ((r32 & 1) == 0) *(unsigned*)(Ow + (size_t)orow * LDO + d0 * 32 + r32) = cvtpk(v, vn); } } }
    if constexpr (F32) {
#pragma unroll
        for (int d0 = 0; d0 < 8; ++d0) S.qr[d0] = pack8(S.tq[2 * d0], S.tq[2 * d0 + 1]); }
    __syncthreads();
#undef RESC
#undef KBASE
#undef ACT
#undef MASKT
#undef SEAM_K0
#undef HALF_STEP
}
#undef ROW
#undef VMW
#undef VMWN
#undef SLOAD_H
#undef SWRITE_HK
#undef SWRITE_HV
#undef SWRITE_H
#undef SLOAD_F
#undef SWRITE_KF

}

__device__ __forceinline__ void fox_bias(PP P, int l, int b, int h, float* bias, float* scr) {
    using namespace cfg;
    const int tid = ltid(), lane = tid & 63, wave = tid >> 6;
    const float* PS = (const float*)(P->ws + WS_PS); const float bf = P->in[I_BF][l * FNH + h];
    float lf[9]; float loc = 0.f;
#pragma unroll
    for (int i = 0; i < 9; ++i) { const int pos = tid * 9 + i; float v = 0.f;
        if (pos < NMETA + SEQ) { const int row = pos < NMETA ? MMAIN + pos : b * SEQ + pos - NMETA; const float z = PS[(size_t)row * PSW + 288 + h] + bf;
            v = fminf(z, 0.f) - log1pf(__expf(-fabsf(z))); }
        loc += v; lf[i] = loc; }
    float inc = loc;
#pragma unroll
    for (int o = 1; o < 64; o <<= 1) { const float t = __shfl_up(inc, o); if (lane >= o) inc += t; }
    if (lane == 63) scr[wave] = inc;
    __syncthreads();
    float base = inc - loc;
    for (int w = 0; w < wave; ++w) base += scr[w];
    constexpr float INV = 1.0f / fox::SCALE;
#pragma unroll
    for (int i = 0; i < 9; ++i) { const int pos = tid * 9 + i; if (pos < NMETA + SEQ) bias[48 + pos] = -(base + lf[i]) * INV; }
    if (tid < 48) bias[tid] = -__builtin_inff();
    __syncthreads();
}
__device__ __forceinline__ void fox_meta(PP P, int h, const float* bias) {
    using namespace cfg;
    const int lane = ltid() & 63, wave = ltid() >> 6;
    const bf16_t* QKV = (const bf16_t*)(P->ws + WS_QKV); bf16_t* Y = (bf16_t*)(P->ws + WS_Y);
    for (int rep = 0; rep < 2; ++rep) { const int i = wave + 8 * rep;
        float s = -__builtin_inff();
        if (lane <= i) { const bf16_t* q = QKV + (size_t)(48 + i) * QKVW + h * 128; const bf16_t* k = QKV + (size_t)(48 + lane) * QKVW + 1024 + h * 128; float dot = 0.f;
            for (int d = 0; d < 128; ++d) dot += bf2f(q[d]) * bf2f(k[d]);
            s = (dot + bias[48 + lane]) * fox::SCALE; }
        const float m = wave_max(s); const float p = (lane <= i) ? __expf(s - m) : 0.f; const float lsum = wave_sum(p);
        float o0 = 0.f, o1 = 0.f;
        for (int j = 0; j <= i; ++j) { const float pj = __shfl(p, j); const bf16_t* v = QKV + (size_t)(48 + j) * QKVW + 2048 + h * 128; o0 += pj * bf2f(v[lane]); o1 += pj * bf2f(v[64 + lane]); }
        const float il = 1.0f / lsum;
        Y[(size_t)(MMAIN + i) * DM + 1024 + h * 128 + lane] = (bf16_t)(pk_bf16(o0 * il, 0.f) & 0xffffu);
        Y[(size_t)(MMAIN + i) * DM + 1024 + h * 128 + 64 + lane] = (bf16_t)(pk_bf16(o1 * il, 0.f) & 0xffffu); }
}
__device__ __forceinline__ fox::BlockRef<__hip_bfloat16, __hip_bfloat16> fox_mk(int a, int idx, const __hip_bfloat16* Qb, const __hip_bfloat16* Kb, const __hip_bfloat16* Vb, __hip_bfloat16* Ob) {
    const int pr = 4 * (a & 1) + (idx >> 1); const int x = (idx & 1) ? 15 - pr : pr;
    fox::BlockRef<__hip_bfloat16, __hip_bfloat16> r; r.Q = Qb + (size_t)x * 256 * cfg::QKVW; r.K = Kb; r.V = Vb; r.O = Ob + (size_t)x * 256 * cfg::DM; r.P0 = 64 + 256 * x; return r; }
__device__ __forceinline__ void fox_wg(PP P, int l, int a, char* lds) {
    using namespace cfg;
    typedef __hip_bfloat16 bf;
    const int bh = a >> 1, b = bh >> 3, h = bh & 7;
    float* bias = (float*)(lds + fox::BIAS_OFF); float* scr = (float*)(lds + fox::SCAN_OFF);
    fox_bias(P, l, b, h, bias, scr);
    const bf* QKV = (const bf*)(P->ws + WS_QKV); bf* Y = (bf*)(P->ws + WS_Y);
    const bf* Kb = QKV + (size_t)b * SEQP * QKVW + 1024 + h * 128; const bf* Vb = Kb + 1024; const bf* Qb = QKV + ((size_t)b * SEQP + 64) * QKVW + h * 128;
    bf* Ob = Y + (size_t)b * SEQ * DM + 1024 + h * 128;
    constexpr int W = 1 << 30;
    fox::Seam<bf> S;
    fox::BlockRef<bf, bf> cur = fox_mk(a, 0, Qb, Kb, Vb, Ob);
    fox::causal_swa_prime<bf, bf>(cur, W, lds, S);
#pragma unroll 1
    for (int idx = 0; idx < 8; ++idx) {
        const fox::BlockRef<bf, bf> nxt = (idx < 7) ? fox_mk(a, idx + 1, Qb, Kb, Vb, Ob) : cur;
        fox::causal_swa_block<bf, bf>(cur, nxt, SEQP, W, lds, S, bias);
        cur = nxt;
    }
    if (b == 0) fox_meta(P, h, bias);
}

#define WS_PTR(T, off) ((T*)(Q->ws + (off)))
#define SEAM() do { PP Qb_ = launder(P); XcdBarrier b_; b_.bar = (unsigned*)(Qb_->ws + WS_CTL); b_.x = xb_xcc_id(); b_.st = (volatile LAS unsigned*)(lds + LDS_BARW); xcd_barrier(b_); } while (0)
__global__ void __launch_bounds__(512, 2) hymba_fwd(Params Pv) {
    using namespace cfg;
    PP P = (PP)__builtin_amdgcn_kernarg_segment_ptr();
    extern __shared__ __attribute__((aligned(16))) unsigned char lds_raw[];
    LAS unsigned char* lds = (LAS unsigned char*)lds_raw;
    if (threadIdx.x < 4) ((LAS unsigned*)(lds + LDS_BARW))[threadIdx.x] = 0u;
    __syncthreads();
    { PP Q = launder(P); (void)xcd_barrier_post((unsigned*)(Q->ws + WS_CTL), (volatile LAS unsigned*)(lds + LDS_BARW)); }

    { PP Q = launder(P); phase_convert(Q, lds); phase_init(Q); }
    SEAM();
    {
        PP Q = launder(P); const unsigned char* wl = Q->ws + WS_W + (size_t)0 * W_LAYER;
        pg8::Gemm g{WS_PTR(const bf16_t, WS_HB), (const bf16_t*)(wl + WO_GU1), MMAIN, NGU, DM}; pg8::StaticOrder S; S.init(MMAIN, NGU, (int)gridDim.x, lbid());
        pg8::EpiGU E{WS_PTR(bf16_t, WS_ACT), WS_PTR(const float, WS_SS) + (size_t)(0) * 8 * MROWS};
        pg8::gemm_phase<pg8::EpiGU, pg8::StaticOrder, true, true>(lds, g, S, E);
        skinny_gu(WS_PTR(const bf16_t, WS_HB), g.Bt, WS_PTR(const float, WS_SSM) + (0) * 2048, WS_PTR(bf16_t, WS_ACT), lds);
    }
    SEAM();
    {
        PP Q = launder(P); const unsigned char* wl = Q->ws + WS_W + (size_t)0 * W_LAYER;
        pg8::Gemm g{WS_PTR(const bf16_t, WS_ACT), (const bf16_t*)(wl + WO_D1), MMAIN, DM, DFF}; pg8::StaticOrder S; S.init(MMAIN, DM, (int)gridDim.x, lbid());
        pg8::EpiRes E{Q->out, WS_PTR(bf16_t, WS_HB), WS_PTR(float, WS_SS) + (size_t)(1) * 8 * MROWS, 0.5f, (LAS float*)(lds + 131072)};
        pg8::gemm_phase<pg8::EpiRes, pg8::StaticOrder, true, true>(lds, g, S, E);
        skinny_res(WS_PTR(const bf16_t, WS_ACT) + (size_t)MMAIN * DFF, DFF, g.Bt, WS_PTR(float, WS_HMETA), WS_PTR(bf16_t, WS_HB), WS_PTR(float, WS_SSM) + (1) * 2048, 0.5f, lds);
    }
    SEAM();
    {
        PP Q = launder(P); const unsigned char* wl = Q->ws + WS_W + (size_t)0 * W_LAYER;
        pg8::Gemm g{WS_PTR(const bf16_t, WS_HB), (const bf16_t*)(wl + WO_IN), MMAIN, NIN, DM}; pg8::StaticOrder S; S.init(MMAIN, NIN, (int)gridDim.x, lbid());
        pg8::EpiP E{WS_PTR(bf16_t, WS_PR), WS_PTR(float, WS_PS), WS_PTR(bf16_t, WS_QKV), WS_PTR(const float, WS_SS) + (size_t)(1) * 8 * MROWS};
        pg8::gemm_phase<pg8::EpiP, pg8::StaticOrder, true, true>(lds, g, S, E);
        skinny_p(WS_PTR(const bf16_t, WS_HB), g.Bt, WS_PTR(const float, WS_SSM) + (1) * 2048, WS_PTR(bf16_t, WS_PR), WS_PTR(float, WS_PS), WS_PTR(bf16_t, WS_QKV), lds);
    }
    SEAM();
    {
        PP Q = launder(P); const int u = lbid();
        if (u < 128) rwkv_chunked(Q, 0, u >> 4, u & 15, lds);
        else fox_wg(Q, 0, u - 128, (char*)lds_raw);
    }
    SEAM();
    { PP Q = launder(P); phase_foxnorm(Q); }
    SEAM();
    {
        PP Q = launder(P); const unsigned char* wl = Q->ws + WS_W + (size_t)0 * W_LAYER;
        pg8::Gemm g{WS_PTR(const bf16_t, WS_Y), (const bf16_t*)(wl + WO_OUT), MMAIN, DM, DM}; pg8::StaticOrder S; S.init(MMAIN, DM, (int)gridDim.x, lbid());
        pg8::EpiRes E{Q->out, WS_PTR(bf16_t, WS_HB), WS_PTR(float, WS_SS) + (size_t)(2) * 8 * MROWS, 1.0f, (LAS float*)(lds + 131072)};
        pg8::gemm_phase<pg8::EpiRes, pg8::StaticOrder, true, true>(lds, g, S, E);
        skinny_res(WS_PTR(const bf16_t, WS_Y) + (size_t)MMAIN * DM, DM, g.Bt, WS_PTR(float, WS_HMETA), WS_PTR(bf16_t, WS_HB), WS_PTR(float, WS_SSM) + (2) * 2048, 1.0f, lds);
    }
    SEAM();
    {
        PP Q = launder(P); const unsigned char* wl = Q->ws + WS_W + (size_t)0 * W_LAYER;
        pg8::Gemm g{WS_PTR(const bf16_t, WS_HB), (const bf16_t*)(wl + WO_GU2), MMAIN, NGU, DM}; pg8::StaticOrder S; S.init(MMAIN, NGU, (int)gridDim.x, lbid());
        pg8::EpiGU E{WS_PTR(bf16_t, WS_ACT), WS_PTR(const float, WS_SS) + (size_t)(2) * 8 * MROWS};
        pg8::gemm_phase<pg8::EpiGU, pg8::StaticOrder, true, true>(lds, g, S, E);
        skinny_gu(WS_PTR(const bf16_t, WS_HB), g.Bt, WS_PTR(const float, WS_SSM) + (2) * 2048, WS_PTR(bf16_t, WS_ACT), lds);
    }
    SEAM();
    {
        PP Q = launder(P); const unsigned char* wl = Q->ws + WS_W + (size_t)0 * W_LAYER;
        pg8::Gemm g{WS_PTR(const bf16_t, WS_ACT), (const bf16_t*)(wl + WO_D2), MMAIN, DM, DFF}; pg8::StaticOrder S; S.init(MMAIN, DM, (int)gridDim.x, lbid());
        pg8::EpiRes E{Q->out, WS_PTR(bf16_t, WS_HB), WS_PTR(float, WS_SS) + (size_t)(3) * 8 * MROWS, 0.5f, (LAS float*)(lds + 131072)};
        pg8::gemm_phase<pg8::EpiRes, pg8::StaticOrder, true, true>(lds, g, S, E);
        skinny_res(WS_PTR(const bf16_t, WS_ACT) + (size_t)MMAIN * DFF, DFF, g.Bt, WS_PTR(float, WS_HMETA), WS_PTR(bf16_t, WS_HB), WS_PTR(float, WS_SSM) + (3) * 2048, 0.5f, lds);
    }
    SEAM();
    {
        PP Q = launder(P); const unsigned char* wl = Q->ws + WS_W + (size_t)1 * W_LAYER;
        pg8::Gemm g{WS_PTR(const bf16_t, WS_HB), (const bf16_t*)(wl + WO_GU1), MMAIN, NGU, DM}; pg8::StaticOrder S; S.init(MMAIN, NGU, (int)gridDim.x, lbid());
        pg8::EpiGU E{WS_PTR(bf16_t, WS_ACT), WS_PTR(const float, WS_SS) + (size_t)(3) * 8 * MROWS};
        pg8::gemm_phase<pg8::EpiGU, pg8::StaticOrder, true, true>(lds, g, S, E);
        skinny_gu(WS_PTR(const bf16_t, WS_HB), g.Bt, WS_PTR(const float, WS_SSM) + (3) * 2048, WS_PTR(bf16_t, WS_ACT), lds);
    }
    SEAM();
    {
        PP Q = launder(P); const unsigned char* wl = Q->ws + WS_W + (size_t)1 * W_LAYER;
        pg8::Gemm g{WS_PTR(const bf16_t, WS_ACT), (const bf16_t*)(wl + WO_D1), MMAIN, DM, DFF}; pg8::StaticOrder S; S.init(MMAIN, DM, (int)gridDim.x, lbid());
        pg8::EpiRes E{Q->out, WS_PTR(bf16_t, WS_HB), WS_PTR(float, WS_SS) + (size_t)(4) * 8 * MROWS, 0.5f, (LAS float*)(lds + 131072)};
        pg8::gemm_phase<pg8::EpiRes, pg8::StaticOrder, true, true>(lds, g, S, E);
        skinny_res(WS_PTR(const bf16_t, WS_ACT) + (size_t)MMAIN * DFF, DFF, g.Bt, WS_PTR(float, WS_HMETA), WS_PTR(bf16_t, WS_HB), WS_PTR(float, WS_SSM) + (4) * 2048, 0.5f, lds);
    }
    SEAM();
    {
        PP Q = launder(P); const unsigned char* wl = Q->ws + WS_W + (size_t)1 * W_LAYER;
        pg8::Gemm g{WS_PTR(const bf16_t, WS_HB), (const bf16_t*)(wl + WO_IN), MMAIN, NIN, DM}; pg8::StaticOrder S; S.init(MMAIN, NIN, (int)gridDim.x, lbid());
        pg8::EpiP E{WS_PTR(bf16_t, WS_PR), WS_PTR(float, WS_PS), WS_PTR(bf16_t, WS_QKV), WS_PTR(const float, WS_SS) + (size_t)(4) * 8 * MROWS};
        pg8::gemm_phase<pg8::EpiP, pg8::StaticOrder, true, true>(lds, g, S, E);
        skinny_p(WS_PTR(const bf16_t, WS_HB), g.Bt, WS_PTR(const float, WS_SSM) + (4) * 2048, WS_PTR(bf16_t, WS_PR), WS_PTR(float, WS_PS), WS_PTR(bf16_t, WS_QKV), lds);
    }
    SEAM();
    {
        PP Q = launder(P); const int u = lbid();
        if (u < 128) rwkv_chunked(Q, 1, u >> 4, u & 15, lds);
        else fox_wg(Q, 1, u - 128, (char*)lds_raw);
    }
    SEAM();
    { PP Q = launder(P); phase_foxnorm(Q); }
    SEAM();
    {
        PP Q = launder(P); const unsigned char* wl = Q->ws + WS_W + (size_t)1 * W_LAYER;
        pg8::Gemm g{WS_PTR(const bf16_t, WS_Y), (const bf16_t*)(wl + WO_OUT), MMAIN, DM, DM}; pg8::StaticOrder S; S.init(MMAIN, DM, (int)gridDim.x, lbid());
        pg8::EpiRes E{Q->out, WS_PTR(bf16_t, WS_HB), WS_PTR(float, WS_SS) + (size_t)(5) * 8 * MROWS, 1.0f, (LAS float*)(lds + 131072)};
        pg8::gemm_phase<pg8::EpiRes, pg8::StaticOrder, true, true>(lds, g, S, E);
        skinny_res(WS_PTR(const bf16_t, WS_Y) + (size_t)MMAIN * DM, DM, g.Bt, WS_PTR(float, WS_HMETA), WS_PTR(bf16_t, WS_HB), WS_PTR(float, WS_SSM) + (5) * 2048, 1.0f, lds);
    }
    SEAM();
    {
        PP Q = launder(P); const unsigned char* wl = Q->ws + WS_W + (size_t)1 * W_LAYER;
        pg8::Gemm g{WS_PTR(const bf16_t, WS_HB), (const bf16_t*)(wl + WO_GU2), MMAIN, NGU, DM}; pg8::StaticOrder S; S.init(MMAIN, NGU, (int)gridDim.x, lbid());
        pg8::EpiGU E{WS_PTR(bf16_t, WS_ACT), WS_PTR(const float, WS_SS) + (size_t)(5) * 8 * MROWS};
        pg8::gemm_phase<pg8::EpiGU, pg8::StaticOrder, true, true>(lds, g, S, E);
        skinny_gu(WS_PTR(const bf16_t, WS_HB), g.Bt, WS_PTR(const float, WS_SSM) + (5) * 2048, WS_PTR(bf16_t, WS_ACT), lds);
    }
    SEAM();
    {
        PP Q = launder(P); const unsigned char* wl = Q->ws + WS_W + (size_t)1 * W_LAYER;
        pg8::Gemm g{WS_PTR(const bf16_t, WS_ACT), (const bf16_t*)(wl + WO_D2), MMAIN, DM, DFF}; pg8::StaticOrder S; S.init(MMAIN, DM, (int)gridDim.x, lbid());
        pg8::EpiRes E{Q->out, WS_PTR(bf16_t, WS_HB), WS_PTR(float, WS_SS) + (size_t)(6) * 8 * MROWS, 0.5f, (LAS float*)(lds + 131072)};
        pg8::gemm_phase<pg8::EpiRes, pg8::StaticOrder, true, true>(lds, g, S, E);
        skinny_res(WS_PTR(const bf16_t, WS_ACT) + (size_t)MMAIN * DFF, DFF, g.Bt, WS_PTR(float, WS_HMETA), WS_PTR(bf16_t, WS_HB), WS_PTR(float, WS_SSM) + (6) * 2048, 0.5f, lds);
    }
    SEAM();
    {
        PP Q = launder(P); const unsigned char* wl = Q->ws + WS_W + (size_t)2 * W_LAYER;
        pg8::Gemm g{WS_PTR(const bf16_t, WS_HB), (const bf16_t*)(wl + WO_GU1), MMAIN, NGU, DM}; pg8::StaticOrder S; S.init(MMAIN, NGU, (int)gridDim.x, lbid());
        pg8::EpiGU E{WS_PTR(bf16_t, WS_ACT), WS_PTR(const float, WS_SS) + (size_t)(6) * 8 * MROWS};
        pg8::gemm_phase<pg8::EpiGU, pg8::StaticOrder, true, true>(lds, g, S, E);
        skinny_gu(WS_PTR(const bf16_t, WS_HB), g.Bt, WS_PTR(const float, WS_SSM) + (6) * 2048, WS_PTR(bf16_t, WS_ACT), lds);
    }
    SEAM();
    {
        PP Q = launder(P); const unsigned char* wl = Q->ws + WS_W + (size_t)2 * W_LAYER;
        pg8::Gemm g{WS_PTR(const bf16_t, WS_ACT), (const bf16_t*)(wl + WO_D1), MMAIN, DM, DFF}; pg8::StaticOrder S; S.init(MMAIN, DM, (int)gridDim.x, lbid());
        pg8::EpiRes E{Q->out, WS_PTR(bf16_t, WS_HB), WS_PTR(float, WS_SS) + (size_t)(7) * 8 * MROWS, 0.5f, (LAS float*)(lds + 131072)};
        pg8::gemm_phase<pg8::EpiRes, pg8::StaticOrder, true, true>(lds, g, S, E);
        skinny_res(WS_PTR(const bf16_t, WS_ACT) + (size_t)MMAIN * DFF, DFF, g.Bt, WS_PTR(float, WS_HMETA), WS_PTR(bf16_t, WS_HB), WS_PTR(float, WS_SSM) + (7) * 2048, 0.5f, lds);
    }
    SEAM();
    {
        PP Q = launder(P); const unsigned char* wl = Q->ws + WS_W + (size_t)2 * W_LAYER;
        pg8::Gemm g{WS_PTR(const bf16_t, WS_HB), (const bf16_t*)(wl + WO_IN), MMAIN, NIN, DM}; pg8::StaticOrder S; S.init(MMAIN, NIN, (int)gridDim.x, lbid());
        pg8::EpiP E{WS_PTR(bf16_t, WS_PR), WS_PTR(float, WS_PS), WS_PTR(bf16_t, WS_QKV), WS_PTR(const float, WS_SS) + (size_t)(7) * 8 * MROWS};
        pg8::gemm_phase<pg8::EpiP, pg8::StaticOrder, true, true>(lds, g, S, E);
        skinny_p(WS_PTR(const bf16_t, WS_HB), g.Bt, WS_PTR(const float, WS_SSM) + (7) * 2048, WS_PTR(bf16_t, WS_PR), WS_PTR(float, WS_PS), WS_PTR(bf16_t, WS_QKV), lds);
    }
    SEAM();
    {
        PP Q = launder(P); const int u = lbid();
        if (u < 128) rwkv_chunked(Q, 2, u >> 4, u & 15, lds);
        else fox_wg(Q, 2, u - 128, (char*)lds_raw);
    }
    SEAM();
    { PP Q = launder(P); phase_foxnorm(Q); }
    SEAM();
    {
        PP Q = launder(P); const unsigned char* wl = Q->ws + WS_W + (size_t)2 * W_LAYER;
        pg8::Gemm g{WS_PTR(const bf16_t, WS_Y), (const bf16_t*)(wl + WO_OUT), MMAIN, DM, DM}; pg8::StaticOrder S; S.init(MMAIN, DM, (int)gridDim.x, lbid());
        pg8::EpiRes E{Q->out, WS_PTR(bf16_t, WS_HB), WS_PTR(float, WS_SS) + (size_t)(8) * 8 * MROWS, 1.0f, (LAS float*)(lds + 131072)};
        pg8::gemm_phase<pg8::EpiRes, pg8::StaticOrder, true, true>(lds, g, S, E);
        skinny_res(WS_PTR(const bf16_t, WS_Y) + (size_t)MMAIN * DM, DM, g.Bt, WS_PTR(float, WS_HMETA), WS_PTR(bf16_t, WS_HB), WS_PTR(float, WS_SSM) + (8) * 2048, 1.0f, lds);
    }
    SEAM();
    {
        PP Q = launder(P); const unsigned char* wl = Q->ws + WS_W + (size_t)2 * W_LAYER;
        pg8::Gemm g{WS_PTR(const bf16_t, WS_HB), (const bf16_t*)(wl + WO_GU2), MMAIN, NGU, DM}; pg8::StaticOrder S; S.init(MMAIN, NGU, (int)gridDim.x, lbid());
        pg8::EpiGU E{WS_PTR(bf16_t, WS_ACT), WS_PTR(const float, WS_SS) + (size_t)(8) * 8 * MROWS};
        pg8::gemm_phase<pg8::EpiGU, pg8::StaticOrder, true, true>(lds, g, S, E);
        skinny_gu(WS_PTR(const bf16_t, WS_HB), g.Bt, WS_PTR(const float, WS_SSM) + (8) * 2048, WS_PTR(bf16_t, WS_ACT), lds);
    }
    SEAM();
    {
        PP Q = launder(P); const unsigned char* wl = Q->ws + WS_W + (size_t)2 * W_LAYER;
        pg8::Gemm g{WS_PTR(const bf16_t, WS_ACT), (const bf16_t*)(wl + WO_D2), MMAIN, DM, DFF}; pg8::StaticOrder S; S.init(MMAIN, DM, (int)gridDim.x, lbid());
        pg8::EpiRes E{Q->out, WS_PTR(bf16_t, WS_HB), WS_PTR(float, WS_SS) + (size_t)(9) * 8 * MROWS, 0.5f, (LAS float*)(lds + 131072)};
        pg8::gemm_phase<pg8::EpiRes, pg8::StaticOrder, true, true>(lds, g, S, E);
        skinny_res(WS_PTR(const bf16_t, WS_ACT) + (size_t)MMAIN * DFF, DFF, g.Bt, WS_PTR(float, WS_HMETA), WS_PTR(bf16_t, WS_HB), WS_PTR(float, WS_SSM) + (9) * 2048, 0.5f, lds);
    }
    SEAM();
    {
        PP Q = launder(P); const unsigned char* wl = Q->ws + WS_W + (size_t)3 * W_LAYER;
        pg8::Gemm g{WS_PTR(const bf16_t, WS_HB), (const bf16_t*)(wl + WO_GU1), MMAIN, NGU, DM}; pg8::StaticOrder S; S.init(MMAIN, NGU, (int)gridDim.x, lbid());
        pg8::EpiGU E{WS_PTR(bf16_t, WS_ACT), WS_PTR(const float, WS_SS) + (size_t)(9) * 8 * MROWS};
        pg8::gemm_phase<pg8::EpiGU, pg8::StaticOrder, true, true>(lds, g, S, E);
        skinny_gu(WS_PTR(const bf16_t, WS_HB), g.Bt, WS_PTR(const float, WS_SSM) + (9) * 2048, WS_PTR(bf16_t, WS_ACT), lds);
    }
    SEAM();
    {
        PP Q = launder(P); const unsigned char* wl = Q->ws + WS_W + (size_t)3 * W_LAYER;
        pg8::Gemm g{WS_PTR(const bf16_t, WS_ACT), (const bf16_t*)(wl + WO_D1), MMAIN, DM, DFF}; pg8::StaticOrder S; S.init(MMAIN, DM, (int)gridDim.x, lbid());
        pg8::EpiRes E{Q->out, WS_PTR(bf16_t, WS_HB), WS_PTR(float, WS_SS) + (size_t)(10) * 8 * MROWS, 0.5f, (LAS float*)(lds + 131072)};
        pg8::gemm_phase<pg8::EpiRes, pg8::StaticOrder, true, true>(lds, g, S, E);
        skinny_res(WS_PTR(const bf16_t, WS_ACT) + (size_t)MMAIN * DFF, DFF, g.Bt, WS_PTR(float, WS_HMETA), WS_PTR(bf16_t, WS_HB), WS_PTR(float, WS_SSM) + (10) * 2048, 0.5f, lds);
    }
    SEAM();
    {
        PP Q = launder(P); const unsigned char* wl = Q->ws + WS_W + (size_t)3 * W_LAYER;
        pg8::Gemm g{WS_PTR(const bf16_t, WS_HB), (const bf16_t*)(wl + WO_IN), MMAIN, NIN, DM}; pg8::StaticOrder S; S.init(MMAIN, NIN, (int)gridDim.x, lbid());
        pg8::EpiP E{WS_PTR(bf16_t, WS_PR), WS_PTR(float, WS_PS), WS_PTR(bf16_t, WS_QKV), WS_PTR(const float, WS_SS) + (size_t)(10) * 8 * MROWS};
        pg8::gemm_phase<pg8::EpiP, pg8::StaticOrder, true, true>(lds, g, S, E);
        skinny_p(WS_PTR(const bf16_t, WS_HB), g.Bt, WS_PTR(const float, WS_SSM) + (10) * 2048, WS_PTR(bf16_t, WS_PR), WS_PTR(float, WS_PS), WS_PTR(bf16_t, WS_QKV), lds);
    }
    SEAM();
    {
        PP Q = launder(P); const int u = lbid();
        if (u < 128) rwkv_chunked(Q, 3, u >> 4, u & 15, lds);
        else fox_wg(Q, 3, u - 128, (char*)lds_raw);
    }
    SEAM();
    { PP Q = launder(P); phase_foxnorm(Q); }
    SEAM();
    {
        PP Q = launder(P); const unsigned char* wl = Q->ws + WS_W + (size_t)3 * W_LAYER;
        pg8::Gemm g{WS_PTR(const bf16_t, WS_Y), (const bf16_t*)(wl + WO_OUT), MMAIN, DM, DM}; pg8::StaticOrder S; S.init(MMAIN, DM, (int)gridDim.x, lbid());
        pg8::EpiRes E{Q->out, WS_PTR(bf16_t, WS_HB), WS_PTR(float, WS_SS) + (size_t)(11) * 8 * MROWS, 1.0f, (LAS float*)(lds + 131072)};
        pg8::gemm_phase<pg8::EpiRes, pg8::StaticOrder, true, true>(lds, g, S, E);
        skinny_res(WS_PTR(const bf16_t, WS_Y) + (size_t)MMAIN * DM, DM, g.Bt, WS_PTR(float, WS_HMETA), WS_PTR(bf16_t, WS_HB), WS_PTR(float, WS_SSM) + (11) * 2048, 1.0f, lds);
    }
    SEAM();
    {
        PP Q = launder(P); const unsigned char* wl = Q->ws + WS_W + (size_t)3 * W_LAYER;
        pg8::Gemm g{WS_PTR(const bf16_t, WS_HB), (const bf16_t*)(wl + WO_GU2), MMAIN, NGU, DM}; pg8::StaticOrder S; S.init(MMAIN, NGU, (int)gridDim.x, lbid());
        pg8::EpiGU E{WS_PTR(bf16_t, WS_ACT), WS_PTR(const float, WS_SS) + (size_t)(11) * 8 * MROWS};
        pg8::gemm_phase<pg8::EpiGU, pg8::StaticOrder, true, true>(lds, g, S, E);
        skinny_gu(WS_PTR(const bf16_t, WS_HB), g.Bt, WS_PTR(const float, WS_SSM) + (11) * 2048, WS_PTR(bf16_t, WS_ACT), lds);
    }
    SEAM();
    {
        PP Q = launder(P); const unsigned char* wl = Q->ws + WS_W + (size_t)3 * W_LAYER;
        pg8::Gemm g{WS_PTR(const bf16_t, WS_ACT), (const bf16_t*)(wl + WO_D2), MMAIN, DM, DFF}; pg8::StaticOrder S; S.init(MMAIN, DM, (int)gridDim.x, lbid());
        pg8::EpiRes E{Q->out, WS_PTR(bf16_t, WS_HB), WS_PTR(float, WS_SS) + (size_t)(12) * 8 * MROWS, 0.5f, (LAS float*)(lds + 131072)};
        pg8::gemm_phase<pg8::EpiRes, pg8::StaticOrder, true, true>(lds, g, S, E);
        skinny_res(WS_PTR(const bf16_t, WS_ACT) + (size_t)MMAIN * DFF, DFF, g.Bt, WS_PTR(float, WS_HMETA), WS_PTR(bf16_t, WS_HB), WS_PTR(float, WS_SSM) + (12) * 2048, 0.5f, lds);
    }
    SEAM();
    { PP Q = launder(P); phase_final(Q); }
}

extern "C" void kernel_launch(void* const* d_in, const int* in_sizes, int n_in, void* d_out, int out_size, void* d_ws, size_t ws_size, hipStream_t stream) {
    using namespace cfg;
    static int grid = 0;
    if (grid == 0) {
        if (n_in != 25 || out_size != MMAIN * DM || ws_size < WS_END) { fprintf(stderr, "kernel_launch: need 25 inputs, out %d, ws >= %zu; got n_in %d out %d ws %zu\n", MMAIN * DM, (size_t)WS_END, n_in, out_size, ws_size); grid = -1; return; }
        int dev = 0, cus = 0, per_cu = 0;
        if (hipGetDevice(&dev) != hipSuccess || hipDeviceGetAttribute(&cus, hipDeviceAttributeMultiprocessorCount, dev) != hipSuccess) { grid = -1; return; }
        if (hipFuncSetAttribute((const void*)hymba_fwd, hipFuncAttributeMaxDynamicSharedMemorySize, LDS_BYTES) != hipSuccess) { fprintf(stderr, "kernel_launch: hipFuncSetAttribute failed\n"); grid = -1; return; }
        if (hipOccupancyMaxActiveBlocksPerMultiprocessor(&per_cu, (const void*)hymba_fwd, 512, LDS_BYTES) != hipSuccess || per_cu < 1) fprintf(stderr, "kernel_launch: occupancy query says %d\n", per_cu);
        (void)hipGetLastError();
        if (cus < 256) { fprintf(stderr, "kernel_launch: built for a 256-CU device (one resident workgroup per CU), found %d CUs\n", cus); grid = -1; return; }
        grid = 256;
    }
    if (grid < 0) return;
    if (hipMemsetAsync((char*)d_ws + WS_CTL, 0, CTL_BYTES, stream) != hipSuccess) return;
    Params p{};
    for (int i = 0; i < 25; ++i) p.in[i] = (const float*)d_in[i];
    p.out = (float*)d_out; p.ws = (unsigned char*)d_ws; p.ph_lo = 0; p.ph_hi = 0;
    hipLaunchKernelGGL(hymba_fwd, dim3(grid), dim3(512), LDS_BYTES, stream, p);
}
```

Before: 25.18 ms.

## Keep residual stream in bf16 only and pipeline RWKV chunk staging

The fp32 residual copy of the hidden state (in the output buffer and the meta buffer) is removed. Residual epilogues now read the bf16 hidden copy, add the GEMM result in fp32 and write bf16 back, which cuts per-GEMM residual traffic from fp32 read+write plus a bf16 write down to a bf16 read+write. The RWKV chunked kernel moves to triple-buffered DMA with a separated stage-A prep and double-buffered gate/value/bonus buffers, so prep overlaps the next chunk, at the cost of more LDS. Accumulating the residual in bf16 loses precision across the depth and may risk tolerance.

```diff
diff --git a/kernel.hip b/kernel.hip
--- a/kernel.hip
+++ b/kernel.hip
@@ -106,26 +106,29 @@
     }
 };
 struct EpiRes {
-    static constexpr bool PERM = false, AFTER_DRAIN = false;
-    float* hmain; bf16_t* hb; float* ssn; float alpha; PG8_LAS float* red;
+    static constexpr bool PERM = true, AFTER_DRAIN = false;
+    bf16_t* hb; float* ssn; float alpha; PG8_LAS float* red;
     __device__ __forceinline__ void operator()(const f32x4 (&acc)[2][2][4][2], const Unit& u, int wr, int wc, int fr, int fq) const {
-        typedef unsigned u32x2v __attribute__((ext_vector_type(2)));
-        float* base = hmain + (size_t)u.pm * BM * 2048;
         bf16_t* bbase = hb + (size_t)u.pm * BM * 2048;
-        const int rl0 = wr * 64 + fr; unsigned off = (unsigned)(rl0 * 2048 + u.pn * BM + wc * 32 + 4 * fq);
-#pragma unroll
-        for (int ai = 0; ai < 2; ++ai)
+        const int rl0 = wr * 64 + fr; unsigned off = (unsigned)(rl0 * 2048 + u.pn * BM + wc * 32 + 8 * fq);
+#pragma unroll
+        for (int ai = 0; ai < 2; ++ai) {
+            u32x4 hv[4][2];
+#pragma unroll
+            for (int m = 0; m < 4; ++m)
+#pragma unroll
+                for (int bj = 0; bj < 2; ++bj) hv[m][bj] = *(const u32x4*)(bbase + (off + (unsigned)((ai * HALF + m * 16) * 2048) + bj * HALF));
 #pragma unroll
             for (int m = 0; m < 4; ++m) { const unsigned o = off + (unsigned)((ai * HALF + m * 16) * 2048); float sq = 0.f;
 #pragma unroll
-                for (int bj = 0; bj < 2; ++bj)
-#pragma unroll
-                    for (int n = 0; n < 2; ++n) { const unsigned oo = o + bj * HALF + n * 16; f32x4 hv = *(const f32x4*)(base + oo); hv = hv + acc[ai][bj][m][n] * alpha; *(f32x4*)(base + oo) = hv;
-                        sq += (hv[0] * hv[0] + hv[1] * hv[1]) + (hv[2] * hv[2] + hv[3] * hv[3]);
-                        u32x2v w; w.x = cvt_pk_bf16(hv[0], hv[1]); w.y = cvt_pk_bf16(hv[2], hv[3]); *(u32x2v*)(bbase + oo) = w; }
+                for (int bj = 0; bj < 2; ++bj) { const u32x4 x = hv[m][bj];
+                    const f32x4 h0 = (f32x4){__uint_as_float(x.x << 16), __uint_as_float(x.x & 0xffff0000u), __uint_as_float(x.y << 16), __uint_as_float(x.y & 0xffff0000u)} + acc[ai][bj][m][0] * alpha;
+                    const f32x4 h1 = (f32x4){__uint_as_float(x.z << 16), __uint_as_float(x.z & 0xffff0000u), __uint_as_float(x.w << 16), __uint_as_float(x.w & 0xffff0000u)} + acc[ai][bj][m][1] * alpha;
+                    sq += ((h0[0] * h0[0] + h0[1] * h0[1]) + (h0[2] * h0[2] + h0[3] * h0[3])) + ((h1[0] * h1[0] + h1[1] * h1[1]) + (h1[2] * h1[2] + h1[3] * h1[3]));
+                    u32x4 w; w.x = cvt_pk_bf16(h0[0], h0[1]); w.y = cvt_pk_bf16(h0[2], h0[3]); w.z = cvt_pk_bf16(h1[0], h1[1]); w.w = cvt_pk_bf16(h1[2], h1[3]); *(u32x4*)(bbase + o + bj * HALF) = w; }
                 sq += __shfl_xor(sq, 16); sq += __shfl_xor(sq, 32);
-                if (fq == 0) red[(rl0 + ai * HALF + m * 16) * 4 + wc] = sq;
-                asm volatile("" ::: "memory"); }
+                if (fq == 0) red[(rl0 + ai * HALF + m * 16) * 4 + wc] = sq; }
+            asm volatile("" ::: "memory"); }
         asm volatile("s_waitcnt lgkmcnt(0)" ::: "memory"); __builtin_amdgcn_s_barrier(); asm volatile("" ::: "memory");
         if (wr == 0) { const int row = wc * 64 + fq * 16 + fr; const float s4 = (red[row * 4] + red[row * 4 + 1]) + (red[row * 4 + 2] + red[row * 4 + 3]); ssn[(size_t)u.pn * 33024 + u.pm * BM + row] = s4; }
     }
@@ -405,15 +408,14 @@
 __device__ __forceinline__ void phase_init(PP P) {
     using namespace cfg;
     const int lane = ltid() & 63, gw = lbid() * 8 + (ltid() >> 6), nw = gridDim.x * 8;
-    float* hmeta = (float*)(P->ws + WS_HMETA); bf16_t* hb = (bf16_t*)(P->ws + WS_HB); float* ss0 = (float*)(P->ws + WS_SS);
+    bf16_t* hb = (bf16_t*)(P->ws + WS_HB); float* ss0 = (float*)(P->ws + WS_SS);
     for (int row = gw; row < MROWS; row += nw) {
         const float* s = row < MMAIN ? P->in[I_X] + (size_t)row * DM : P->in[I_META] + (size_t)(row - MMAIN) * DM;
-        float* d = row < MMAIN ? P->out + (size_t)row * DM : hmeta + (size_t)(row - MMAIN) * DM;
         float sq = 0.f;
 #pragma unroll
-        for (int i = 0; i < 8; ++i) { f32x4 v = (f32x4){0.f, 0.f, 0.f, 0.f}; if (row < MMAIN + NMETA) v = *(const f32x4*)(s + i * 256 + lane * 4);
-            *(f32x4*)(d + i * 256 + lane * 4) = v; sq += (v[0] * v[0] + v[1] * v[1]) + (v[2] * v[2] + v[3] * v[3]);
-            u32x2 w; w.x = pk_bf16(v[0], v[1]); w.y = pk_bf16(v[2], v[3]); *(u32x2*)(hb + (size_t)row * DM + i * 256 + lane * 4) = w; }
+        for (int i = 0; i < 4; ++i) { f32x4 v0 = (f32x4){0.f, 0.f, 0.f, 0.f}, v1 = v0; if (row < MMAIN + NMETA) { v0 = *(const f32x4*)(s + i * 512 + lane * 8); v1 = *(const f32x4*)(s + i * 512 + lane * 8 + 4); }
+            sq += ((v0[0] * v0[0] + v0[1] * v0[1]) + (v0[2] * v0[2] + v0[3] * v0[3])) + ((v1[0] * v1[0] + v1[1] * v1[1]) + (v1[2] * v1[2] + v1[3] * v1[3]));
+            u32x4 w; w.x = pk_bf16(v0[0], v0[1]); w.y = pk_bf16(v0[2], v0[3]); w.z = pk_bf16(v1[0], v1[1]); w.w = pk_bf16(v1[2], v1[3]); *(u32x4*)(hb + (size_t)row * DM + i * 512 + lane * 8) = w; }
         sq = wave_sum(sq);
         if (lane < 8) ss0[(size_t)lane * MROWS + row] = lane == 0 ? sq : 0.f;
         if (row >= MMAIN && row < MMAIN + NMETA) { float* ssm0 = (float*)(P->ws + WS_SSM); ssm0[lane * 16 + (row - MMAIN)] = lane == 0 ? sq : 0.f; ssm0[(64 + lane) * 16 + (row - MMAIN)] = 0.f; }
@@ -440,14 +442,19 @@
 __device__ __forceinline__ void phase_final(PP P) {
     using namespace cfg;
     const int lane = ltid() & 63, gw = lbid() * 8 + (ltid() >> 6), nw = gridDim.x * 8;
-    const float* g = P->in[I_FINN];
+    const float* g = P->in[I_FINN]; const bf16_t* hb = (const bf16_t*)(P->ws + WS_HB);
     for (int row = gw; row < MMAIN; row += nw) {
         float* d = P->out + (size_t)row * DM; f32x4 v[8]; float sq = 0.f;
 #pragma unroll
-        for (int i = 0; i < 8; ++i) { v[i] = *(const f32x4*)(d + i * 256 + lane * 4); sq += (v[i][0] * v[i][0] + v[i][1] * v[i][1]) + (v[i][2] * v[i][2] + v[i][3] * v[i][3]); }
+        for (int i = 0; i < 4; ++i) { const u32x4 x = *(const u32x4*)(hb + (size_t)row * DM + i * 512 + lane * 8);
+            v[2 * i] = (f32x4){__uint_as_float(x.x << 16), __uint_as_float(x.x & 0xffff0000u), __uint_as_float(x.y << 16), __uint_as_float(x.y & 0xffff0000u)};
+            v[2 * i + 1] = (f32x4){__uint_as_float(x.z << 16), __uint_as_float(x.z & 0xffff0000u), __uint_as_float(x.w << 16), __uint_as_float(x.w & 0xffff0000u)}; }
+#pragma unroll
+        for (int i = 0; i < 8; ++i) sq += (v[i][0] * v[i][0] + v[i][1] * v[i][1]) + (v[i][2] * v[i][2] + v[i][3] * v[i][3]);
         sq = wave_sum(sq); const float rs = __builtin_amdgcn_rsqf(sq * (1.0f / 2048.0f) + NORM_EPS);
 #pragma unroll
-        for (int i = 0; i < 8; ++i) { const f32x4 gv = *(const f32x4*)(g + i * 256 + lane * 4); *(f32x4*)(d + i * 256 + lane * 4) = v[i] * rs * gv; }
+        for (int i = 0; i < 4; ++i) { const f32x4 g0 = *(const f32x4*)(g + i * 512 + lane * 8), g1 = *(const f32x4*)(g + i * 512 + lane * 8 + 4);
+            *(f32x4*)(d + i * 512 + lane * 8) = v[2 * i] * rs * g0; *(f32x4*)(d + i * 512 + lane * 8 + 4) = v[2 * i + 1] * rs * g1; }
     }
 }
 
@@ -533,8 +540,8 @@
 typedef short bf16x8_t __attribute__((ext_vector_type(8)));
 typedef short bf16x4_t __attribute__((ext_vector_type(4)));
 namespace rk {
-constexpr int RAWF0 = 0, RAWF1 = 18432, RAWH0 = 36864, RAWH1 = 43008, LXB = 49152, RS = 58368, KS = 62464, VS = 66560, KKN = 70656, ATP = 74752, RTP = 76800, BTP = 78848, KTP = 80896,
-              BHT = 82944, KHT = 84992, VT = 87040, GT = 89088, AAK = 89344, RB = 89856, RKM = 90368, TINV = 90880, GG = 91392, YR = 95488, BONP = 99584, LDS_END = 99840;
+constexpr int RAWF = 0, RAWF_SZ = 18432, RAWH = 55296, RAWH_SZ = 6144, LXB = 73728, RS = 82944, KS = 87040, VS = 91136, KKN = 95232, ATP = 99328, RTP = 101376, BTP = 103424, KTP = 105472,
+              BHT = 107520, KHT = 109568, VT = 111616, GT = 113664, AAK = 113920, RB = 114432, RKM = 114944, TINV = 115456, GG = 115968  , VF = 124160  , YR = 132352, BONP = 136448  , LDS_END = 136960;
 }
 template <int CTRL> __device__ __forceinline__ float dpp_f(float v) { return __builtin_bit_cast(float, __builtin_amdgcn_update_dpp(0, __builtin_bit_cast(int, v), CTRL, 0xf, 0xf, true)); }
 __device__ __forceinline__ float row_sum16(float v) { v += dpp_f<0xB1>(v); v += dpp_f<0x4E>(v); v += dpp_f<0x141>(v); v += dpp_f<0x140>(v); return v; }
@@ -557,7 +564,7 @@
     LAS bf16_t* BHt = (LAS bf16_t*)(lds + rk::BHT); LAS bf16_t* KHt = (LAS bf16_t*)(lds + rk::KHT); LAS bf16_t* Vt = (LAS bf16_t*)(lds + rk::VT);
     LAS float* GTm = (LAS float*)(lds + rk::GT);
     LAS bf16_t* AAKm = (LAS bf16_t*)(lds + rk::AAK); LAS bf16_t* RBm = (LAS bf16_t*)(lds + rk::RB); LAS bf16_t* RKm = (LAS bf16_t*)(lds + rk::RKM); LAS bf16_t* TINVm = (LAS bf16_t*)(lds + rk::TINV);
-    LAS float* Gm = (LAS float*)(lds + rk::GG); LAS float* YRm = (LAS float*)(lds + rk::YR); LAS float* BONP = (LAS float*)(lds + rk::BONP);
+    LAS float* YRm = (LAS float*)(lds + rk::YR);
     const int hj = h * 64 + lane;
     const float mur = mu[hj], muk = mu[1024 + hj], muv = mu[2048 + hj], kkw = P->in[I_KK][l * RW + hj], lnw = P->in[I_LNW][l * RW + hj], lnb = P->in[I_LNB][l * RW + hj];
     float mul[5];
@@ -579,35 +586,41 @@
     f32x4 ST[4];
 #pragma unroll
     for (int kb = 0; kb < 4; ++kb) ST[kb] = (f32x4){0.f, 0.f, 0.f, 0.f};
-#define RK_DMA(c_, fbuf_, hbuf_) do { const int row0_ = ((c_) == 0) ? MMAIN : b * SEQ + ((c_) - 1) * 16; \
+#define RK_DMA(c_) do { const int cc_ = (c_); const int row0_ = (cc_ == 0) ? MMAIN : b * SEQ + (cc_ - 1) * 16; const int bi_ = cc_ % 3; \
         _Pragma("unroll") for (int i_ = 0; i_ < 3; ++i_) { const int wp_ = wave + 8 * i_; if (wp_ < 18) { const int x_ = wp_ * 64 + lane; \
-            __builtin_amdgcn_global_load_lds((const unsigned*)(PS + (size_t)(row0_ + x_ / 72) * PSW + (x_ % 72) * 4), (LAS unsigned*)(lds + (fbuf_) + wp_ * 1024), 16, 0, 0); } } \
+            __builtin_amdgcn_global_load_lds((const unsigned*)(PS + (size_t)(row0_ + x_ / 72) * PSW + (x_ % 72) * 4), (LAS unsigned*)(lds + rk::RAWF + bi_ * rk::RAWF_SZ + wp_ * 1024), 16, 0, 0); } } \
         if (wave < 6) { const int y_ = wave * 64 + lane; \
-            __builtin_amdgcn_global_load_lds((const unsigned*)(PR + (size_t)(row0_ + y_ / 24) * PRW + ((y_ % 24) >> 3) * 1024 + h * 64 + (y_ & 7) * 8), (LAS unsigned*)(lds + (hbuf_) + wave * 1024), 16, 0, 0); } } while (0)
-    RK_DMA(0, rk::RAWF0, rk::RAWH0);
-    for (int e = tid; e < 288; e += 512) ((LAS float*)(lds + rk::RAWF1))[15 * 288 + e] = 0.f;
-    for (int e = tid; e < 96; e += 512) ((LAS unsigned*)(lds + rk::RAWH1))[15 * 96 + e] = 0u;
+            __builtin_amdgcn_global_load_lds((const unsigned*)(PR + (size_t)(row0_ + y_ / 24) * PRW + ((y_ % 24) >> 3) * 1024 + h * 64 + (y_ & 7) * 8), (LAS unsigned*)(lds + rk::RAWH + bi_ * rk::RAWH_SZ + wave * 1024), 16, 0, 0); } } while (0)
+#define RK_STAGE_A(ca_, t_) do { const int t = (t_); const int bc_ = (ca_) % 3, bp_ = ((ca_) + 2) % 3; \
+        LAS const float* cF_ = (LAS const float*)(lds + rk::RAWF + bc_ * rk::RAWF_SZ); LAS const float* pF_ = (LAS const float*)(lds + rk::RAWF + bp_ * rk::RAWF_SZ); \
+        LAS const bf16_t* cH_ = (LAS const bf16_t*)(lds + rk::RAWH + bc_ * rk::RAWH_SZ); LAS const bf16_t* pH_ = (LAS const bf16_t*)(lds + rk::RAWH + bp_ * rk::RAWH_SZ); \
+        LAS const float* ctF = cF_ + t * 288; LAS const float* ptF = (t == 0) ? pF_ + 15 * 288 : cF_ + (t - 1) * 288; \
+        LAS const bf16_t* ctH = cH_ + t * 192; LAS const bf16_t* ptH = (t == 0) ? pH_ + 15 * 192 : cH_ + (t - 1) * 192; \
+        const float rc = bf2f(ctH[lane]), kc = bf2f(ctH[64 + lane]), vc = bf2f(ctH[128 + lane]); \
+        const float rs = rc + (bf2f(ptH[lane]) - rc) * mur, ks = kc + (bf2f(ptH[64 + lane]) - kc) * muk, vs = vc + (bf2f(ptH[128 + lane]) - vc) * muv; \
+        RSm[t * 64 + lane] = rs; KSm[t * 64 + lane] = ks; VSm[t * 64 + lane] = vs; \
+        const float kkr = ks * kkw; const float n2 = wave_sum_dpp(kkr * kkr); KKNm[t * 64 + lane] = kkr * __builtin_amdgcn_rsqf(fmaxf(n2, 1e-24f)); \
+        _Pragma("unroll") for (int q = 0; q < 5; ++q) { const int i = lane + 64 * q; if (i < 288) { const float xc = ctF[i]; const float x = xc + (ptF[i] - xc) * mul[q]; \
+                LXB[t * 288 + i] = bf1(q == 0 ? fast_tanh(x) : (q == 1 ? x : fast_sigmoid(x))); } } } while (0)
+#define RK_STAGE_F(cf_, t_) do { const int t = (t_); const int par_ = (cf_) & 1; const int rowF_ = ((cf_) == 0) ? MMAIN : b * SEQ + ((cf_) - 1) * 16; \
+        LAS const float* Gp_ = (LAS const float*)(lds + rk::GG + par_ * 4096); LAS const float* Vp_ = (LAS const float*)(lds + rk::VF + par_ * 4096); LAS const float* Bp_ = (LAS const float*)(lds + rk::BONP + par_ * 256); \
+        const float yv = YRm[t * 64 + lane]; \
+        const float mean = wave_sum_dpp(yv) * (1.0f / 64.0f); const float d = yv - mean; const float var = wave_sum_dpp(d * d) * (1.0f / 64.0f); \
+        const float yn = d * __builtin_amdgcn_rsqf(var + LNX_EPS) * lnw + lnb; \
+        const float bonus = (Bp_[t] + Bp_[16 + t]) + (Bp_[32 + t] + Bp_[48 + t]); \
+        const float o = (yn + bonus * Vp_[t * 64 + lane]) * Gp_[t * 64 + lane]; \
+        if ((cf_) > 0 || b == 0) Y[(size_t)(rowF_ + t) * DM + hj] = bf1(o); } while (0)
+    RK_DMA(0); RK_DMA(1);
+    for (int e = tid; e < 288; e += 512) ((LAS float*)(lds + rk::RAWF + 2 * rk::RAWF_SZ))[15 * 288 + e] = 0.f;
+    for (int e = tid; e < 96; e += 512) ((LAS unsigned*)(lds + rk::RAWH + 2 * rk::RAWH_SZ))[15 * 96 + e] = 0u;
     asm volatile("s_waitcnt vmcnt(0)" ::: "memory");
+    RK_BAR();
+    RK_STAGE_A(0, wave); RK_STAGE_A(0, wave + 8);
     RK_BAR();
 #pragma unroll 1
     for (int c = 0; c < 257; ++c) {
-        const int row0 = (c == 0) ? MMAIN : b * SEQ + (c - 1) * 16;
-        LAS const float* curF = (LAS const float*)(lds + ((c & 1) ? rk::RAWF1 : rk::RAWF0)); LAS const float* othF = (LAS const float*)(lds + ((c & 1) ? rk::RAWF0 : rk::RAWF1));
-        LAS const bf16_t* curH = (LAS const bf16_t*)(lds + ((c & 1) ? rk::RAWH1 : rk::RAWH0)); LAS const bf16_t* othH = (LAS const bf16_t*)(lds + ((c & 1) ? rk::RAWH0 : rk::RAWH1));
-#pragma unroll
-        for (int rep = 0; rep < 2; ++rep) { const int t = wave + 8 * rep;
-            LAS const float* ctF = curF + t * 288; LAS const float* ptF = (t == 0) ? othF + 15 * 288 : curF + (t - 1) * 288;
-            LAS const bf16_t* ctH = curH + t * 192; LAS const bf16_t* ptH = (t == 0) ? othH + 15 * 192 : curH + (t - 1) * 192;
-            const float rc = bf2f(ctH[lane]), kc = bf2f(ctH[64 + lane]), vc = bf2f(ctH[128 + lane]);
-            const float rs = rc + (bf2f(ptH[lane]) - rc) * mur, ks = kc + (bf2f(ptH[64 + lane]) - kc) * muk, vs = vc + (bf2f(ptH[128 + lane]) - vc) * muv;
-            RSm[t * 64 + lane] = rs; KSm[t * 64 + lane] = ks; VSm[t * 64 + lane] = vs;
-            const float kkr = ks * kkw; const float n2 = wave_sum_dpp(kkr * kkr); KKNm[t * 64 + lane] = kkr * __builtin_amdgcn_rsqf(fmaxf(n2, 1e-24f));
-#pragma unroll
-            for (int q = 0; q < 5; ++q) { const int i = lane + 64 * q; if (i < 288) { const float xc = ctF[i]; const float x = xc + (ptF[i] - xc) * mul[q];
-                    LXB[t * 288 + i] = bf1(q == 0 ? fast_tanh(x) : (q == 1 ? x : fast_sigmoid(x))); } } }
-        RK_BAR();
-        if (c + 1 < 257) { if (c & 1) RK_DMA(c + 1, rk::RAWF0, rk::RAWH0); else RK_DMA(c + 1, rk::RAWF1, rk::RAWH1); }
         if (wave < 4) {
+            LAS float* BONPc = (LAS float*)(lds + rk::BONP + (c & 1) * 256);
             f32x4 accW = (f32x4){0.f, 0.f, 0.f, 0.f}, accA = accW;
 #pragma unroll
             for (int s = 0; s < 2; ++s) { const bf16x8_t aw = *(const LAS bf16x8_t*)(LXB + n * 288 + 32 * s + 8 * g), aa = *(const LAS bf16x8_t*)(LXB + n * 288 + 64 + 32 * s + 8 * g);
@@ -631,17 +644,21 @@
                 bh[r] = bb * e_hat; kh[r] = kmod * e_hat; bon[r] = rs * kmod * rkk; }
             *(LAS bf16x4_t*)(BHt + key * 16 + 4 * g) = pack4(bh[0], bh[1], bh[2], bh[3]); *(LAS bf16x4_t*)(KHt + key * 16 + 4 * g) = pack4(kh[0], kh[1], kh[2], kh[3]);
 #pragma unroll
-            for (int r = 0; r < 4; ++r) { const float x = row_sum16(bon[r]); if (n == 0) BONP[kw * 16 + 4 * g + r] = x; }
+            for (int r = 0; r < 4; ++r) { const float x = row_sum16(bon[r]); if (n == 0) BONPc[kw * 16 + 4 * g + r] = x; }
             if (g == 0) GTm[key] = eT;
         } else {
+            LAS float* Gc = (LAS float*)(lds + rk::GG + (c & 1) * 4096); LAS float* VFc = (LAS float*)(lds + rk::VF + (c & 1) * 4096);
             f32x4 accG = (f32x4){0.f, 0.f, 0.f, 0.f};
 #pragma unroll
             for (int s = 0; s < 5; ++s) { const bf16x8_t ag = *(const LAS bf16x8_t*)(LXB + n * 288 + 128 + 32 * s + 8 * g); accG = __builtin_amdgcn_mfma_f32_16x16x32_bf16(ag, fB[s], accG, 0, 0, 0); }
-#pragma unroll
-            for (int r = 0; r < 4; ++r) Gm[(4 * g + r) * 64 + key] = accG[r];
-            *(LAS bf16x4_t*)(Vt + key * 16 + 4 * g) = pack4(VSm[(4 * g) * 64 + key], VSm[(4 * g + 1) * 64 + key], VSm[(4 * g + 2) * 64 + key], VSm[(4 * g + 3) * 64 + key]);
+            float vv[4];
+#pragma unroll
+            for (int r = 0; r < 4; ++r) { Gc[(4 * g + r) * 64 + key] = accG[r]; vv[r] = VSm[(4 * g + r) * 64 + key]; VFc[(4 * g + r) * 64 + key] = vv[r]; }
+            *(LAS bf16x4_t*)(Vt + key * 16 + 4 * g) = pack4(vv[0], vv[1], vv[2], vv[3]);
         }
+        asm volatile("s_waitcnt vmcnt(0)" ::: "memory");
         RK_BAR();
+        if (c + 2 < 257) RK_DMA(c + 2);
         if (wave < 4) {
             LAS const bf16_t* X = (wave < 2) ? ATp : RTp; LAS const bf16_t* Yi = (wave & 1) ? KTp : BTp;
             f32x4 acc = (f32x4){0.f, 0.f, 0.f, 0.f};
@@ -655,14 +672,18 @@
             if (wave == 0) {
                 float Tc[16];
 #pragma unroll
-                for (int t = 0; t < 16; ++t) { float val = (t == n) ? 1.0f : 0.0f;
-#pragma unroll
-                    for (int i = 0; i < t; ++i) val += rdlane(mv[t & 3], i + 16 * (t >> 2)) * Tc[i];
-                    Tc[t] = val; }
+                for (int t = 0; t < 16; ++t) { float v0 = (t == n) ? 1.0f : 0.0f, v1 = 0.f;
+#pragma unroll
+                    for (int i = 0; i < t; ++i) { const float a = rdlane(mv[t & 3], i + 16 * (t >> 2)); if (i & 1) v1 += a * Tc[i]; else v0 += a * Tc[i]; }
+                    Tc[t] = v0 + v1; __builtin_amdgcn_sched_barrier(0); }
                 if (g == 0) {
 #pragma unroll
                     for (int t = 0; t < 16; ++t) TINVm[t * 16 + n] = bf1(Tc[t]); }
             }
+        }
+        if (wave >= 1) {
+            if (c + 1 < 257) { RK_STAGE_A(c + 1, wave - 1); RK_STAGE_A(c + 1, wave + 6); if (wave < 3) RK_STAGE_A(c + 1, wave + 13); }
+            if (c >= 1) { RK_STAGE_F(c - 1, wave - 1); RK_STAGE_F(c - 1, wave + 6); if (wave < 3) RK_STAGE_F(c - 1, wave + 13); }
         }
         RK_BAR();
         if (wave < 4) {
@@ -690,18 +711,13 @@
                 ST[kb] = a; }
         }
         RK_BAR();
-        if (c > 0 || b == 0) {
-#pragma unroll
-            for (int rep = 0; rep < 2; ++rep) { const int t = wave + 8 * rep; const float yv = YRm[t * 64 + lane];
-                const float mean = wave_sum_dpp(yv) * (1.0f / 64.0f); const float d = yv - mean; const float var = wave_sum_dpp(d * d) * (1.0f / 64.0f);
-                const float yn = d * __builtin_amdgcn_rsqf(var + LNX_EPS) * lnw + lnb;
-                const float bonus = (BONP[t] + BONP[16 + t]) + (BONP[32 + t] + BONP[48 + t]);
-                const float o = (yn + bonus * VSm[t * 64 + lane]) * Gm[t * 64 + lane];
-                Y[(size_t)(row0 + t) * DM + hj] = bf1(o); } }
-        asm volatile("s_waitcnt vmcnt(0)" ::: "memory");
-        RK_BAR();
-    }
+    }
+    RK_STAGE_F(256, wave); RK_STAGE_F(256, wave + 8);
+    asm volatile("s_waitcnt vmcnt(0)" ::: "memory");
+    RK_BAR();
 #undef RK_DMA
+#undef RK_STAGE_A
+#undef RK_STAGE_F
 }
 
 __device__ __forceinline__ f32x4 sk_dot(const bf16_t* a, const bf16_t* b, int nsteps) {
@@ -729,14 +745,14 @@
         for (int r = 0; r < 4; ++r) { const float gv = gt[r] * rs[r], uv = up[r] * rs[r]; act[(size_t)(MMAIN + 4 * g + r) * DFF + 16 * ti + n] = bf1(gv * __builtin_amdgcn_rcpf(1.0f + __builtin_amdgcn_exp2f(-1.4426950408889634f * gv)) * uv); } }
     __syncthreads();
 }
-__device__ __forceinline__ void skinny_res(const bf16_t* A16, int K, const bf16_t* Bt, float* hmeta, bf16_t* hb, float* ssm_out, float alpha, LAS unsigned char* lds) {
+__device__ __forceinline__ void skinny_res(const bf16_t* A16, int K, const bf16_t* Bt, bf16_t* hb, float* ssm_out, float alpha, LAS unsigned char* lds) {
     using namespace cfg; SK_HEAD
     const int kqs = K / 4;
     if (ti < DM / 16) part[(wave * 2) * 64 + lane] = sk_dot(A16 + (size_t)n * K + kqs * kq + 8 * g, Bt + (size_t)(16 * ti + n) * K + kqs * kq + 8 * g, kqs / 32);
     __syncthreads();
     if (ti < DM / 16 && kq == 0) { f32x4 acc; SK_COMBINE(acc, 0);
 #pragma unroll
-        for (int r = 0; r < 4; ++r) { const int m = 4 * g + r, col = 16 * ti + n; const float hv = hmeta[m * DM + col] + alpha * acc[r]; hmeta[m * DM + col] = hv; hb[(size_t)(MMAIN + m) * DM + col] = bf1(hv);
+        for (int r = 0; r < 4; ++r) { const int m = 4 * g + r, col = 16 * ti + n; bf16_t* p = hb + (size_t)(MMAIN + m) * DM + col; const float hv = bf2f(*p) + alpha * acc[r]; *p = bf1(hv);
             const float sq = row_sum16(hv * hv); if (n == 0) ssm_out[ti * 16 + m] = sq; } }
     __syncthreads();
 }
@@ -1079,9 +1095,9 @@
     {
         PP Q = launder(P); const unsigned char* wl = Q->ws + WS_W + (size_t)0 * W_LAYER;
         pg8::Gemm g{WS_PTR(const bf16_t, WS_ACT), (const bf16_t*)(wl + WO_D1), MMAIN, DM, DFF}; pg8::StaticOrder S; S.init(MMAIN, DM, (int)gridDim.x, lbid());
-        pg8::EpiRes E{Q->out, WS_PTR(bf16_t, WS_HB), WS_PTR(float, WS_SS) + (size_t)(1) * 8 * MROWS, 0.5f, (LAS float*)(lds + 131072)};
+        pg8::EpiRes E{WS_PTR(bf16_t, WS_HB), WS_PTR(float, WS_SS) + (size_t)(1) * 8 * MROWS, 0.5f, (LAS float*)(lds + 131072)};
         pg8::gemm_phase<pg8::EpiRes, pg8::StaticOrder, true, true>(lds, g, S, E);
-        skinny_res(WS_PTR(const bf16_t, WS_ACT) + (size_t)MMAIN * DFF, DFF, g.Bt, WS_PTR(float, WS_HMETA), WS_PTR(bf16_t, WS_HB), WS_PTR(float, WS_SSM) + (1) * 2048, 0.5f, lds);
+        skinny_res(WS_PTR(const bf16_t, WS_ACT) + (size_t)MMAIN * DFF, DFF, g.Bt, WS_PTR(bf16_t, WS_HB), WS_PTR(float, WS_SSM) + (1) * 2048, 0.5f, lds);
     }
     SEAM();
     {
@@ -1103,9 +1119,9 @@
     {
         PP Q = launder(P); const unsigned char* wl = Q->ws + WS_W + (size_t)0 * W_LAYER;
         pg8::Gemm g{WS_PTR(const bf16_t, WS_Y), (const bf16_t*)(wl + WO_OUT), MMAIN, DM, DM}; pg8::StaticOrder S; S.init(MMAIN, DM, (int)gridDim.x, lbid());
-        pg8::EpiRes E{Q->out, WS_PTR(bf16_t, WS_HB), WS_PTR(float, WS_SS) + (size_t)(2) * 8 * MROWS, 1.0f, (LAS float*)(lds + 131072)};
+        pg8::EpiRes E{WS_PTR(bf16_t, WS_HB), WS_PTR(float, WS_SS) + (size_t)(2) * 8 * MROWS, 1.0f, (LAS float*)(lds + 131072)};
         pg8::gemm_phase<pg8::EpiRes, pg8::StaticOrder, true, true>(lds, g, S, E);
-        skinny_res(WS_PTR(const bf16_t, WS_Y) + (size_t)MMAIN * DM, DM, g.Bt, WS_PTR(float, WS_HMETA), WS_PTR(bf16_t, WS_HB), WS_PTR(float, WS_SSM) + (2) * 2048, 1.0f, lds);
+        skinny_res(WS_PTR(const bf16_t, WS_Y) + (size_t)MMAIN * DM, DM, g.Bt, WS_PTR(bf16_t, WS_HB), WS_PTR(float, WS_SSM) + (2) * 2048, 1.0f, lds);
     }
     SEAM();
     {
@@ -1119,9 +1135,9 @@
     {
         PP Q = launder(P); const unsigned char* wl = Q->ws + WS_W + (size_t)0 * W_LAYER;
         pg8::Gemm g{WS_PTR(const bf16_t, WS_ACT), (const bf16_t*)(wl + WO_D2), MMAIN, DM, DFF}; pg8::StaticOrder S; S.init(MMAIN, DM, (int)gridDim.x, lbid());
-        pg8::EpiRes E{Q->out, WS_PTR(bf16_t, WS_HB), WS_PTR(float, WS_SS) + (size_t)(3) * 8 * MROWS, 0.5f, (LAS float*)(lds + 131072)};
+        pg8::EpiRes E{WS_PTR(bf16_t, WS_HB), WS_PTR(float, WS_SS) + (size_t)(3) * 8 * MROWS, 0.5f, (LAS float*)(lds + 131072)};
         pg8::gemm_phase<pg8::EpiRes, pg8::StaticOrder, true, true>(lds, g, S, E);
-        skinny_res(WS_PTR(const bf16_t, WS_ACT) + (size_t)MMAIN * DFF, DFF, g.Bt, WS_PTR(float, WS_HMETA), WS_PTR(bf16_t, WS_HB), WS_PTR(float, WS_SSM) + (3) * 2048, 0.5f, lds);
+        skinny_res(WS_PTR(const bf16_t, WS_ACT) + (size_t)MMAIN * DFF, DFF, g.Bt, WS_PTR(bf16_t, WS_HB), WS_PTR(float, WS_SSM) + (3) * 2048, 0.5f, lds);
     }
     SEAM();
     {
@@ -1135,9 +1151,9 @@
     {
         PP Q = launder(P); const unsigned char* wl = Q->ws + WS_W + (size_t)1 * W_LAYER;
         pg8::Gemm g{WS_PTR(const bf16_t, WS_ACT), (const bf16_t*)(wl + WO_D1), MMAIN, DM, DFF}; pg8::StaticOrder S; S.init(MMAIN, DM, (int)gridDim.x, lbid());
-        pg8::EpiRes E{Q->out, WS_PTR(bf16_t, WS_HB), WS_PTR(float, WS_SS) + (size_t)(4) * 8 * MROWS, 0.5f, (LAS float*)(lds + 131072)};
+        pg8::EpiRes E{WS_PTR(bf16_t, WS_HB), WS_PTR(float, WS_SS) + (size_t)(4) * 8 * MROWS, 0.5f, (LAS float*)(lds + 131072)};
         pg8::gemm_phase<pg8::EpiRes, pg8::StaticOrder, true, true>(lds, g, S, E);
-        skinny_res(WS_PTR(const bf16_t, WS_ACT) + (size_t)MMAIN * DFF, DFF, g.Bt, WS_PTR(float, WS_HMETA), WS_PTR(bf16_t, WS_HB), WS_PTR(float, WS_SSM) + (4) * 2048, 0.5f, lds);
+        skinny_res(WS_PTR(const bf16_t, WS_ACT) + (size_t)MMAIN * DFF, DFF, g.Bt, WS_PTR(bf16_t, WS_HB), WS_PTR(float, WS_SSM) + (4) * 2048, 0.5f, lds);
     }
     SEAM();
     {
@@ -1159,9 +1175,9 @@
     {
         PP Q = launder(P); const unsigned char* wl = Q->ws + WS_W + (size_t)1 * W_LAYER;
         pg8::Gemm g{WS_PTR(const bf16_t, WS_Y), (const bf16_t*)(wl + WO_OUT), MMAIN, DM, DM}; pg8::StaticOrder S; S.init(MMAIN, DM, (int)gridDim.x, lbid());
-        pg8::EpiRes E{Q->out, WS_PTR(bf16_t, WS_HB), WS_PTR(float, WS_SS) + (size_t)(5) * 8 * MROWS, 1.0f, (LAS float*)(lds + 131072)};
+        pg8::EpiRes E{WS_PTR(bf16_t, WS_HB), WS_PTR(float, WS_SS) + (size_t)(5) * 8 * MROWS, 1.0f, (LAS float*)(lds + 131072)};
         pg8::gemm_phase<pg8::EpiRes, pg8::StaticOrder, true, true>(lds, g, S, E);
-        skinny_res(WS_PTR(const bf16_t, WS_Y) + (size_t)MMAIN * DM, DM, g.Bt, WS_PTR(float, WS_HMETA), WS_PTR(bf16_t, WS_HB), WS_PTR(float, WS_SSM) + (5) * 2048, 1.0f, lds);
+        skinny_res(WS_PTR(const bf16_t, WS_Y) + (size_t)MMAIN * DM, DM, g.Bt, WS_PTR(bf16_t, WS_HB), WS_PTR(float, WS_SSM) + (5) * 2048, 1.0f, lds);
     }
     SEAM();
     {
@@ -1175,9 +1191,9 @@
     {
         PP Q = launder(P); const unsigned char* wl = Q->ws + WS_W + (size_t)1 * W_LAYER;
         pg8::Gemm g{WS_PTR(const bf16_t, WS_ACT), (const bf16_t*)(wl + WO_D2), MMAIN, DM, DFF}; pg8::StaticOrder S; S.init(MMAIN, DM, (int)gridDim.x, lbid());
-        pg8::EpiRes E{Q->out, WS_PTR(bf16_t, WS_HB), WS_PTR(float, WS_SS) + (size_t)(6) * 8 * MROWS, 0.5f, (LAS float*)(lds + 131072)};
+        pg8::EpiRes E{WS_PTR(bf16_t, WS_HB), WS_PTR(float, WS_SS) + (size_t)(6) * 8 * MROWS, 0.5f, (LAS float*)(lds + 131072)};
         pg8::gemm_phase<pg8::EpiRes, pg8::StaticOrder, true, true>(lds, g, S, E);
-        skinny_res(WS_PTR(const bf16_t, WS_ACT) + (size_t)MMAIN * DFF, DFF, g.Bt, WS_PTR(float, WS_HMETA), WS_PTR(bf16_t, WS_HB), WS_PTR(float, WS_SSM) + (6) * 2048, 0.5f, lds);
+        skinny_res(WS_PTR(const bf16_t, WS_ACT) + (size_t)MMAIN * DFF, DFF, g.Bt, WS_PTR(bf16_t, WS_HB), WS_PTR(float, WS_SSM) + (6) * 2048, 0.5f, lds);
     }
     SEAM();
     {
@@ -1191,9 +1207,9 @@
     {
         PP Q = launder(P); const unsigned char* wl = Q->ws + WS_W + (size_t)2 * W_LAYER;
         pg8::Gemm g{WS_PTR(const bf16_t, WS_ACT), (const bf16_t*)(wl + WO_D1), MMAIN, DM, DFF}; pg8::StaticOrder S; S.init(MMAIN, DM, (int)gridDim.x, lbid());
-        pg8::EpiRes E{Q->out, WS_PTR(bf16_t, WS_HB), WS_PTR(float, WS_SS) + (size_t)(7) * 8 * MROWS, 0.5f, (LAS float*)(lds + 131072)};
+        pg8::EpiRes E{WS_PTR(bf16_t, WS_HB), WS_PTR(float, WS_SS) + (size_t)(7) * 8 * MROWS, 0.5f, (LAS float*)(lds + 131072)};
         pg8::gemm_phase<pg8::EpiRes, pg8::StaticOrder, true, true>(lds, g, S, E);
-        skinny_res(WS_PTR(const bf16_t, WS_ACT) + (size_t)MMAIN * DFF, DFF, g.Bt, WS_PTR(float, WS_HMETA), WS_PTR(bf16_t, WS_HB), WS_PTR(float, WS_SSM) + (7) * 2048, 0.5f, lds);
+        skinny_res(WS_PTR(const bf16_t, WS_ACT) + (size_t)MMAIN * DFF, DFF, g.Bt, WS_PTR(bf16_t, WS_HB), WS_PTR(float, WS_SSM) + (7) * 2048, 0.5f, lds);
     }
     SEAM();
     {
@@ -1215,9 +1231,9 @@
     {
         PP Q = launder(P); const unsigned char* wl = Q->ws + WS_W + (size_t)2 * W_LAYER;
         pg8::Gemm g{WS_PTR(const bf16_t, WS_Y), (const bf16_t*)(wl + WO_OUT), MMAIN, DM, DM}; pg8::StaticOrder S; S.init(MMAIN, DM, (int)gridDim.x, lbid());
-        pg8::EpiRes E{Q->out, WS_PTR(bf16_t, WS_HB), WS_PTR(float, WS_SS) + (size_t)(8) * 8 * MROWS, 1.0f, (LAS float*)(lds + 131072)};
+        pg8::EpiRes E{WS_PTR(bf16_t, WS_HB), WS_PTR(float, WS_SS) + (size_t)(8) * 8 * MROWS, 1.0f, (LAS float*)(lds + 131072)};
         pg8::gemm_phase<pg8::EpiRes, pg8::StaticOrder, true, true>(lds, g, S, E);
-        skinny_res(WS_PTR(const bf16_t, WS_Y) + (size_t)MMAIN * DM, DM, g.Bt, WS_PTR(float, WS_HMETA), WS_PTR(bf16_t, WS_HB), WS_PTR(float, WS_SSM) + (8) * 2048, 1.0f, lds);
+        skinny_res(WS_PTR(const bf16_t, WS_Y) + (size_t)MMAIN * DM, DM, g.Bt, WS_PTR(bf16_t, WS_HB), WS_PTR(float, WS_SSM) + (8) * 2048, 1.0f, lds);
     }
     SEAM();
     {
@@ -1231,9 +1247,9 @@
     {
         PP Q = launder(P); const unsigned char* wl = Q->ws + WS_W + (size_t)2 * W_LAYER;
         pg8::Gemm g{WS_PTR(const bf16_t, WS_ACT), (const bf16_t*)(wl + WO_D2), MMAIN, DM, DFF}; pg8::StaticOrder S; S.init(MMAIN, DM, (int)gridDim.x, lbid());
-        pg8::EpiRes E{Q->out, WS_PTR(bf16_t, WS_HB), WS_PTR(float, WS_SS) + (size_t)(9) * 8 * MROWS, 0.5f, (LAS float*)(lds + 131072)};
+        pg8::EpiRes E{WS_PTR(bf16_t, WS_HB), WS_PTR(float, WS_SS) + (size_t)(9) * 8 * MROWS, 0.5f, (LAS float*)(lds + 131072)};
         pg8::gemm_phase<pg8::EpiRes, pg8::StaticOrder, true, true>(lds, g, S, E);
-        skinny_res(WS_PTR(const bf16_t, WS_ACT) + (size_t)MMAIN * DFF, DFF, g.Bt, WS_PTR(float, WS_HMETA), WS_PTR(bf16_t, WS_HB), WS_PTR(float, WS_SSM) + (9) * 2048, 0.5f, lds);
+        skinny_res(WS_PTR(const bf16_t, WS_ACT) + (size_t)MMAIN * DFF, DFF, g.Bt, WS_PTR(bf16_t, WS_HB), WS_PTR(float, WS_SSM) + (9) * 2048, 0.5f, lds);
     }
     SEAM();
     {
@@ -1247,9 +1263,9 @@
     {
         PP Q = launder(P); const unsigned char* wl = Q->ws + WS_W + (size_t)3 * W_LAYER;
         pg8::Gemm g{WS_PTR(const bf16_t, WS_ACT), (const bf16_t*)(wl + WO_D1), MMAIN, DM, DFF}; pg8::StaticOrder S; S.init(MMAIN, DM, (int)gridDim.x, lbid());
-        pg8::EpiRes E{Q->out, WS_PTR(bf16_t, WS_HB), WS_PTR(float, WS_SS) + (size_t)(10) * 8 * MROWS, 0.5f, (LAS float*)(lds + 131072)};
+        pg8::EpiRes E{WS_PTR(bf16_t, WS_HB), WS_PTR(float, WS_SS) + (size_t)(10) * 8 * MROWS, 0.5f, (LAS float*)(lds + 131072)};
         pg8::gemm_phase<pg8::EpiRes, pg8::StaticOrder, true, true>(lds, g, S, E);
-        skinny_res(WS_PTR(const bf16_t, WS_ACT) + (size_t)MMAIN * DFF, DFF, g.Bt, WS_PTR(float, WS_HMETA), WS_PTR(bf16_t, WS_HB), WS_PTR(float, WS_SSM) + (10) * 2048, 0.5f, lds);
+        skinny_res(WS_PTR(const bf16_t, WS_ACT) + (size_t)MMAIN * DFF, DFF, g.Bt, WS_PTR(bf16_t, WS_HB), WS_PTR(float, WS_SSM) + (10) * 2048, 0.5f, lds);
     }
     SEAM();
     {
@@ -1271,9 +1287,9 @@
     {
         PP Q = launder(P); const unsigned char* wl = Q->ws + WS_W + (size_t)3 * W_LAYER;
         pg8::Gemm g{WS_PTR(const bf16_t, WS_Y), (const bf16_t*)(wl + WO_OUT), MMAIN, DM, DM}; pg8::StaticOrder S; S.init(MMAIN, DM, (int)gridDim.x, lbid());
-        pg8::EpiRes E{Q->out, WS_PTR(bf16_t, WS_HB), WS_PTR(float, WS_SS) + (size_t)(11) * 8 * MROWS, 1.0f, (LAS float*)(lds + 131072)};
+        pg8::EpiRes E{WS_PTR(bf16_t, WS_HB), WS_PTR(float, WS_SS) + (size_t)(11) * 8 * MROWS, 1.0f, (LAS float*)(lds + 131072)};
         pg8::gemm_phase<pg8::EpiRes, pg8::StaticOrder, true, true>(lds, g, S, E);
-        skinny_res(WS_PTR(const bf16_t, WS_Y) + (size_t)MMAIN * DM, DM, g.Bt, WS_PTR(float, WS_HMETA), WS_PTR(bf16_t, WS_HB), WS_PTR(float, WS_SSM) + (11) * 2048, 1.0f, lds);
+        skinny_res(WS_PTR(const bf16_t, WS_Y) + (size_t)MMAIN * DM, DM, g.Bt, WS_PTR(bf16_t, WS_HB), WS_PTR(float, WS_SSM) + (11) * 2048, 1.0f, lds);
     }
     SEAM();
     {
@@ -1287,9 +1303,9 @@
     {
         PP Q = launder(P); const unsigned char* wl = Q->ws + WS_W + (size_t)3 * W_LAYER;
         pg8::Gemm g{WS_PTR(const bf16_t, WS_ACT), (const bf16_t*)(wl + WO_D2), MMAIN, DM, DFF}; pg8::StaticOrder S; S.init(MMAIN, DM, (int)gridDim.x, lbid());
-        pg8::EpiRes E{Q->out, WS_PTR(bf16_t, WS_HB), WS_PTR(float, WS_SS) + (size_t)(12) * 8 * MROWS, 0.5f, (LAS float*)(lds + 131072)};
+        pg8::EpiRes E{WS_PTR(bf16_t, WS_HB), WS_PTR(float, WS_SS) + (size_t)(12) * 8 * MROWS, 0.5f, (LAS float*)(lds + 131072)};
         pg8::gemm_phase<pg8::EpiRes, pg8::StaticOrder, true, true>(lds, g, S, E);
-        skinny_res(WS_PTR(const bf16_t, WS_ACT) + (size_t)MMAIN * DFF, DFF, g.Bt, WS_PTR(float, WS_HMETA), WS_PTR(bf16_t, WS_HB), WS_PTR(float, WS_SSM) + (12) * 2048, 0.5f, lds);
+        skinny_res(WS_PTR(const bf16_t, WS_ACT) + (size_t)MMAIN * DFF, DFF, g.Bt, WS_PTR(bf16_t, WS_HB), WS_PTR(float, WS_SSM) + (12) * 2048, 0.5f, lds);
     }
     SEAM();
     { PP Q = launder(P); phase_final(Q); }
```

New measurement: 23.44 ms. 1.07x faster.
